# Optimization experiments

Hardware: AMD Instinct MI355X
Metric: run time of the kernel (lower is better)

## Reference

```python
"""One layer of a hybrid decoder trunk with a Griffin-style gated parallel merge of two token mixers.

Per layer:
  x = x + 0.5 * SwiGLU_1(RMSNorm(x))                          # macaron half-step FFN
  h = RMSNorm(x)
  [q_r,k_r,v_r,g_r | q_a,k_a,v_a | u_A,u_B] = h @ W_in          # ONE combined input projection
  y_A = (silu(g_r) * headRMS(Retention_chunkwise(rot(q_r), rot(k_r), v_r))) @ W_oA   # RetNet branch -> D
  y_B = DilatedAttention(q_a, k_a, v_a) @ W_oB                   # LongNet branch (NoPE) -> D
  x = x + (sigmoid(u_A) * y_A + sigmoid(u_B) * y_B) @ W_o        # gated merge, ONE output projection
  x = x + 0.5 * SwiGLU_2(RMSNorm(x))                          # macaron half-step FFN
out = RMSNorm_final(x)

Inputs: x (BATCH, SEQ, D_MODEL) float32 plus per-layer weights stacked over DEPTH.
Output: (BATCH, SEQ, D_MODEL).
"""
import jax, jax.numpy as jnp
from jax import lax
import numpy as np

D_MODEL = 4096
BATCH = 4
SEQ = 2048
DEPTH = 1

RET_HEADS = 8
RET_HEAD_DIM = 256
RET_WIDTH = RET_HEADS * RET_HEAD_DIM
RET_CHUNK = 128
ROPE_BASE = 10000.0
ATTN_GROUPS = ((128, 1), (512, 4), (2048, 16))
ATTN_HEADS_PER_GROUP = 4
ATTN_HEAD_DIM = 128
ATTN_WIDTH = len(ATTN_GROUPS) * ATTN_HEADS_PER_GROUP * ATTN_HEAD_DIM
ATTN_OUT_WIDTH = ATTN_HEADS_PER_GROUP * ATTN_HEAD_DIM
D_FF = 11008
EPS = 1e-6
NEG_INF = -1e30

IN_SIZES = (RET_WIDTH, RET_WIDTH, RET_WIDTH, RET_WIDTH,
            ATTN_WIDTH, ATTN_WIDTH, ATTN_WIDTH,
            D_MODEL, D_MODEL)
IN_WIDTH = sum(IN_SIZES)
IN_SPLITS = tuple(int(s) for s in np.cumsum(IN_SIZES)[:-1])


def rmsnorm(x, g):
    x32 = x.astype(jnp.float32)
    y = x32 * lax.rsqrt(jnp.mean(x32 * x32, axis=-1, keepdims=True) + EPS)
    return (y * g.astype(jnp.float32)).astype(x.dtype)


def swiglu(h, w_gate, w_up, w_down):
    return (jax.nn.silu(h @ w_gate) * (h @ w_up)) @ w_down


def rotary(x):
    S, d = x.shape[1], x.shape[-1]
    pos = jnp.arange(S, dtype=jnp.float32)
    inv_freq = ROPE_BASE ** (-jnp.arange(0, d, 2, dtype=jnp.float32) / d)
    ang = pos[:, None] * inv_freq[None, :]
    cos, sin = jnp.cos(ang)[None, :, None, :], jnp.sin(ang)[None, :, None, :]
    x32 = x.astype(jnp.float32)
    x1, x2 = x32[..., : d // 2], x32[..., d // 2:]
    return jnp.concatenate([x1 * cos - x2 * sin, x2 * cos + x1 * sin], axis=-1)


def retention_chunkwise(q, k, v):
    """Multi-scale retention, chunkwise recurrent form. q,k: (B,S,H,dk) f32, v: (B,S,H,dv)."""
    B_, S, H, dk = q.shape
    dv = v.shape[-1]
    C = RET_CHUNK
    nc = S // C
    log_g = jnp.log(1.0 - 2.0 ** (-5.0 - jnp.arange(H, dtype=jnp.float32)))
    idx = jnp.arange(C, dtype=jnp.float32)
    diff = idx[:, None] - idx[None, :]
    decay_in = jnp.where(diff >= 0, jnp.exp(log_g[:, None, None] * jnp.maximum(diff, 0.0)), 0.0)
    xi = jnp.exp(log_g[:, None] * (idx + 1.0))[None, None]
    zeta = jnp.exp(log_g[:, None] * (C - 1.0 - idx))
    g_chunk = jnp.exp(log_g * C)
    qc = q.astype(jnp.float32).reshape(B_, nc, C, H, dk)
    kc = k.astype(jnp.float32).reshape(B_, nc, C, H, dk) * (dk ** -0.5)
    vc = v.astype(jnp.float32).reshape(B_, nc, C, H, dv)
    scores = jnp.einsum('bnihd,bnjhd->bnhij', qc, kc) * decay_in[None, None]
    y_inner = jnp.einsum('bnhij,bnjhe->bnihe', scores, vc)
    kv = jnp.einsum('bnjhd,hj,bnjhe->bnhde', kc, zeta, vc)

    def step(R, kv_n):
        return R * g_chunk[None, :, None, None] + kv_n, R

    _, R_prev = lax.scan(step, jnp.zeros((B_, H, dk, dv), jnp.float32), jnp.moveaxis(kv, 1, 0))
    R_prev = jnp.moveaxis(R_prev, 0, 1)
    y_cross = jnp.einsum('bnihd,bnhde->bnihe', qc * jnp.moveaxis(xi, 3, 2)[..., None].squeeze(-1)[..., None] if False else qc * jnp.transpose(xi, (0, 1, 3, 2))[..., None], R_prev)
    return (y_inner + y_cross).reshape(B_, S, H, dv)


def dilated_group_attention(q, k, v, window, dilation):
    """Causal dilated sliding-window attention for one head group.
    Query t attends keys t, t-r, t-2r, ..., t-window (gathered by stride).
    q,k,v: (B,S,Hg,dh). Returns normalised output (B,S,Hg,dh) and log-denominator (B,S,Hg)."""
    B_, S, Hg, dh = q.shape
    r = dilation
    L = window // dilation
    U = S // r
    nb = -(-U // L)
    Up = nb * L

    def to_classes(t):
        t = t.astype(jnp.float32).reshape(B_, U, r, Hg, dh).transpose(0, 2, 3, 1, 4)
        t = jnp.pad(t, ((0, 0), (0, 0), (0, 0), (0, Up - U), (0, 0)))
        return t.reshape(B_, r, Hg, nb, L, dh)

    qb, kb, vb = to_classes(q), to_classes(k), to_classes(v)

    def with_prev(t):
        prev = jnp.pad(t, ((0, 0), (0, 0), (0, 0), (1, 0), (0, 0), (0, 0)))[:, :, :, :-1]
        return jnp.concatenate([prev, t], axis=4)

    kw, vw = with_prev(kb), with_prev(vb)
    s = jnp.einsum('brhnid,brhnjd->brhnij', qb, kw) * (dh ** -0.5)
    i = jnp.arange(L)[:, None]
    j = jnp.arange(2 * L)[None, :]
    dist = i + L - j
    band = (dist >= 0) & (dist <= L)
    not_before_start = (jnp.arange(nb)[:, None, None] > 0) | (j[None] >= L)
    mask = band[None] & not_before_start
    s = jnp.where(mask, s, NEG_INF)
    m = jnp.max(s, axis=-1, keepdims=True)
    p = jnp.exp(s - m)
    den = jnp.sum(p, axis=-1)
    o = jnp.einsum('brhnij,brhnjd->brhnid', p, vw) / den[..., None]
    lse = m[..., 0] + jnp.log(den)
    o = o.reshape(B_, r, Hg, Up, dh)[:, :, :, :U].transpose(0, 3, 1, 2, 4).reshape(B_, S, Hg, dh)
    lse = lse.reshape(B_, r, Hg, Up)[..., :U].transpose(0, 3, 1, 2).reshape(B_, S, Hg)
    return o, lse


def dilated_attention(q, k, v):
    """q,k,v: (B,S,ATTN_WIDTH). Head groups with (window, dilation) pairs; head i of every group
    is merged by softmax over the groups' log-denominators. Returns (B,S,ATTN_OUT_WIDTH)."""
    B_, S, _ = q.shape
    n_heads = len(ATTN_GROUPS) * ATTN_HEADS_PER_GROUP
    q = q.reshape(B_, S, n_heads, ATTN_HEAD_DIM)
    k = k.reshape(B_, S, n_heads, ATTN_HEAD_DIM)
    v = v.reshape(B_, S, n_heads, ATTN_HEAD_DIM)
    outs, lses = [], []
    for gi, (window, dilation) in enumerate(ATTN_GROUPS):
        sl = slice(gi * ATTN_HEADS_PER_GROUP, (gi + 1) * ATTN_HEADS_PER_GROUP)
        o, lse = dilated_group_attention(q[:, :, sl], k[:, :, sl], v[:, :, sl], window, dilation)
        outs.append(o)
        lses.append(lse)
    o = jnp.stack(outs, axis=0)
    alpha = jax.nn.softmax(jnp.stack(lses, axis=0), axis=0)
    y = jnp.sum(alpha[..., None] * o, axis=0)
    return y.reshape(B_, S, ATTN_OUT_WIDTH)


def head_rms(y):
    return y * lax.rsqrt(jnp.mean(y * y, axis=-1, keepdims=True) + EPS)


def setup_inputs(seed: int = 0) -> dict:
    key = jax.random.key(seed)
    ks = jax.random.split(key, 16)
    nrm = lambda k, shape, fan_in: jax.random.normal(k, shape, jnp.float32) * (fan_in ** -0.5)
    gain = lambda k: 1.0 + 0.05 * jax.random.normal(k, (DEPTH, D_MODEL), jnp.float32)
    return {
        "x": jax.random.normal(ks[0], (BATCH, SEQ, D_MODEL), jnp.float32),
        "ffn1_norm": gain(ks[1]),
        "ffn1_w_gate": nrm(ks[2], (DEPTH, D_MODEL, D_FF), D_MODEL),
        "ffn1_w_up": nrm(ks[3], (DEPTH, D_MODEL, D_FF), D_MODEL),
        "ffn1_w_down": nrm(ks[4], (DEPTH, D_FF, D_MODEL), D_FF),
        "mix_norm": gain(ks[5]),
        "w_in": nrm(ks[6], (DEPTH, D_MODEL, IN_WIDTH), D_MODEL),
        "w_out_ret": nrm(ks[7], (DEPTH, RET_WIDTH, D_MODEL), RET_WIDTH),
        "w_out_attn": nrm(ks[8], (DEPTH, ATTN_OUT_WIDTH, D_MODEL), ATTN_OUT_WIDTH),
        "w_out": nrm(ks[9], (DEPTH, D_MODEL, D_MODEL), D_MODEL),
        "ffn2_norm": gain(ks[10]),
        "ffn2_w_gate": nrm(ks[11], (DEPTH, D_MODEL, D_FF), D_MODEL),
        "ffn2_w_up": nrm(ks[12], (DEPTH, D_MODEL, D_FF), D_MODEL),
        "ffn2_w_down": nrm(ks[13], (DEPTH, D_FF, D_MODEL), D_FF),
        "final_norm": 1.0 + 0.05 * jax.random.normal(ks[14], (D_MODEL,), jnp.float32),
    }


def reference(x, ffn1_norm, ffn1_w_gate, ffn1_w_up, ffn1_w_down, mix_norm, w_in,
              w_out_ret, w_out_attn, w_out, ffn2_norm, ffn2_w_gate, ffn2_w_up, ffn2_w_down,
              final_norm):
    B_, S, _ = x.shape
    for l in range(DEPTH):
        x = x + 0.5 * swiglu(rmsnorm(x, ffn1_norm[l]), ffn1_w_gate[l], ffn1_w_up[l], ffn1_w_down[l])
        h = rmsnorm(x, mix_norm[l])
        q_r, k_r, v_r, g_r, q_a, k_a, v_a, u_ret, u_attn = jnp.split(h @ w_in[l], IN_SPLITS, axis=-1)
        q_r = rotary(q_r.reshape(B_, S, RET_HEADS, RET_HEAD_DIM))
        k_r = rotary(k_r.reshape(B_, S, RET_HEADS, RET_HEAD_DIM))
        y_ret = head_rms(retention_chunkwise(q_r, k_r, v_r.reshape(B_, S, RET_HEADS, RET_HEAD_DIM)))
        y_ret = (jax.nn.silu(g_r.astype(jnp.float32)) * y_ret.reshape(B_, S, RET_WIDTH)).astype(x.dtype)
        y_ret = y_ret @ w_out_ret[l]
        y_attn = dilated_attention(q_a, k_a, v_a).astype(x.dtype) @ w_out_attn[l]
        merged = jax.nn.sigmoid(u_ret) * y_ret + jax.nn.sigmoid(u_attn) * y_attn
        x = x + merged @ w_out[l]
        x = x + 0.5 * swiglu(rmsnorm(x, ffn2_norm[l]), ffn2_w_gate[l], ffn2_w_up[l], ffn2_w_down[l])
    return rmsnorm(x, final_norm)
```

## Files before the change

kernel.hip:

```cpp
#include <hip/hip_runtime.h>
#include <cstdio>
#include <cstdint>
namespace pg8 {
#define PG8_LAS __attribute__((address_space(3)))
typedef unsigned short bf16_t;
typedef short bf16x8 __attribute__((ext_vector_type(8)));
typedef float f32x4 __attribute__((ext_vector_type(4)));
typedef unsigned u32x4 __attribute__((ext_vector_type(4)));
constexpr int BM = 256, BK = 64, HALF = 128, HTB = HALF * BK * 2  , STAGE_BYTES = 8 * HTB, NXCD = 8, WGM = 8;

__host__ __device__ __forceinline__ int lds_byte(int r, int c) { const int st = (r >> 4) * 2 + (c >> 5), rr = r & 15, cc = c & 31, ob = rr * 64 + cc * 2; return st * 1024 + (ob ^ (((ob >> 9) & 1) << 5)); }
__host__ __device__ __forceinline__ void stage_rc(int b, int& R, int& C) { const int st = b / 1024, sb = b % 1024, swz = sb ^ (((sb >> 9) & 1) << 5); R = (st >> 1) * 16 + swz / 64; C = (st & 1) * 32 + (swz % 64) / 2; }
__host__ __device__ __forceinline__ int perm32(int rho) { const int n = rho >> 4, i = rho & 15; return 8 * (i >> 2) + 4 * n + (i & 3); }

struct Unit { int pm, pn; };
struct Gemm { const bf16_t* A; const bf16_t* Bt; int M, N, K; };

struct StaticOrder {
    int nM, nN, nwg, G, c;
    __host__ __device__ void init(int M, int N, int G_, int c_) { nM = M / BM; nN = N / BM; nwg = nM * nN; G = G_; c = c_; }
    __host__ __device__ bool next(int i, Unit& u) const {
        const long L = (long)i * G + c; if (L >= nwg) return false;
        int wgid = (int)L; { const int q = nwg / NXCD, r = nwg % NXCD, xcd = wgid % NXCD, off = wgid / NXCD; wgid = (xcd < r ? xcd * (q + 1) : r * (q + 1) + (xcd - r) * q) + off; }
        const int nig = WGM * nN, gid = wgid / nig, fm = gid * WGM, gsz = (nM - fm) < WGM ? (nM - fm) : WGM;
        u.pm = fm + ((wgid % nig) % gsz); u.pn = (wgid % nig) / gsz; return true;
    }
    __device__ __forceinline__ void a_ready(const Unit&) const {}
    __device__ __forceinline__ void done(const Unit&) const {}
};

__device__ __forceinline__ unsigned cvt_pk_bf16(float lo, float hi) { unsigned r; asm volatile("v_cvt_pk_bf16_f32 %0, %1, %2" : "=v"(r) : "v"(lo), "v"(hi)); return r; }
typedef float f32x2 __attribute__((ext_vector_type(2)));
typedef unsigned u32x2 __attribute__((ext_vector_type(2)));
__device__ __forceinline__ float sigm(float v) { return __builtin_amdgcn_rcpf(1.0f + __builtin_amdgcn_exp2f(-1.4426950408889634f * v)); }
__device__ __forceinline__ f32x4 sigm4(f32x4 v) { return (f32x4){sigm(v[0]), sigm(v[1]), sigm(v[2]), sigm(v[3])}; }
__device__ __forceinline__ f32x4 bfx4_lo(u32x4 w) { return (f32x4){__uint_as_float(w.x << 16), __uint_as_float(w.x & 0xffff0000u), __uint_as_float(w.y << 16), __uint_as_float(w.y & 0xffff0000u)}; }
__device__ __forceinline__ f32x4 bfx4_hi(u32x4 w) { return (f32x4){__uint_as_float(w.z << 16), __uint_as_float(w.z & 0xffff0000u), __uint_as_float(w.w << 16), __uint_as_float(w.w & 0xffff0000u)}; }
__device__ __forceinline__ u32x4 pack8(f32x4 a, f32x4 b) { u32x4 w; w.x = cvt_pk_bf16(a[0], a[1]); w.y = cvt_pk_bf16(a[2], a[3]); w.z = cvt_pk_bf16(b[0], b[1]); w.w = cvt_pk_bf16(b[2], b[3]); return w; }

struct EpiSwiGLU {
    static constexpr bool PERM = true, AFTER_DRAIN = false;
    bf16_t* H; int ldh; const float* rstd;
    __device__ __forceinline__ void operator()(const f32x4 (&acc)[2][2][4][2], const Unit& u, int wr, int wc, int fr, int fq) const {
        const int row0 = u.pm * BM + wr * 64 + fr, col0 = u.pn * HALF + wc * 32 + 8 * fq;
#pragma unroll
        for (int ai = 0; ai < 2; ++ai)
#pragma unroll
            for (int m = 0; m < 4; ++m) { const int row = row0 + ai * HALF + m * 16; const float rs = rstd[row];
                const f32x4 g0 = acc[ai][0][m][0] * rs, g1 = acc[ai][0][m][1] * rs, u0 = acc[ai][1][m][0] * rs, u1 = acc[ai][1][m][1] * rs;
                const f32x4 h0 = g0 * sigm4(g0) * u0, h1 = g1 * sigm4(g1) * u1;
                *(u32x4*)(H + (size_t)row * ldh + col0) = pack8(h0, h1); }
    }
};
struct EpiResid {
    static constexpr bool PERM = false, AFTER_DRAIN = false;
    const float* base; float* out; bf16_t* xb; float* part; int ldc; float scale;
    __device__ __forceinline__ void operator()(const f32x4 (&acc)[2][2][4][2], const Unit& u, int wr, int wc, int fr, int fq) const {
        const int row0 = u.pm * BM + wr * 64 + fr, col0 = u.pn * BM + wc * 32 + 4 * fq;
#pragma unroll
        for (int ai = 0; ai < 2; ++ai)
#pragma unroll
            for (int m = 0; m < 4; ++m) { const int row = row0 + ai * HALF + m * 16; const size_t off = (size_t)row * ldc + col0; float ss = 0.f;
#pragma unroll
                for (int bj = 0; bj < 2; ++bj)
#pragma unroll
                    for (int n = 0; n < 2; ++n) { const f32x4 b = *(const f32x4*)(base + off + bj * HALF + n * 16); const f32x4 v = b + acc[ai][bj][m][n] * scale;
                        *(f32x4*)(out + off + bj * HALF + n * 16) = v; ss += (v[0] * v[0] + v[1] * v[1]) + (v[2] * v[2] + v[3] * v[3]);
                        if (xb) { u32x2 w; w.x = cvt_pk_bf16(v[0], v[1]); w.y = cvt_pk_bf16(v[2], v[3]); *(u32x2*)(xb + off + bj * HALF + n * 16) = w; } }
                ss += __shfl_xor(ss, 16); ss += __shfl_xor(ss, 32);
                if (fq == 0) part[(size_t)row * 64 + u.pn * 4 + wc] = ss; }
    }
};
struct EpiInProj {
    static constexpr bool PERM = true, AFTER_DRAIN = false;
    bf16_t* P; int ldp; const float* rstd; const float* ropec; const float* ropes;
    __device__ __forceinline__ void operator()(const f32x4 (&acc)[2][2][4][2], const Unit& u, int wr, int wc, int fr, int fq) const {
        const int row0 = u.pm * BM + wr * 64 + fr, d0 = wc * 32 + 8 * fq, col0 = u.pn * BM + d0; const int pn = u.pn;
#pragma unroll
        for (int ai = 0; ai < 2; ++ai)
#pragma unroll
            for (int m = 0; m < 4; ++m) { const int row = row0 + ai * HALF + m * 16; const float rs = rstd[row];
                f32x4 a0 = acc[ai][0][m][0] * rs, a1 = acc[ai][0][m][1] * rs, b0 = acc[ai][1][m][0] * rs, b1 = acc[ai][1][m][1] * rs;
                if (pn < 16) { const int pos = row & 2047; const float* cp = ropec + pos * 128 + d0; const float* sp = ropes + pos * 128 + d0;
                    const f32x4 c0 = *(const f32x4*)cp, c1 = *(const f32x4*)(cp + 4), s0 = *(const f32x4*)sp, s1 = *(const f32x4*)(sp + 4);
                    const float sc = pn < 8 ? 1.0f : 0.0625f;
                    const f32x4 x0 = (a0 * c0 - b0 * s0) * sc, x1 = (a1 * c1 - b1 * s1) * sc, y0 = (b0 * c0 + a0 * s0) * sc, y1 = (b1 * c1 + a1 * s1) * sc;
                    a0 = x0; a1 = x1; b0 = y0; b1 = y1; }
                else if (pn < 24) { }
                else if (pn < 32) { a0 = a0 * sigm4(a0); a1 = a1 * sigm4(a1); b0 = b0 * sigm4(b0); b1 = b1 * sigm4(b1); }
                else if (pn < 38) { const float sc = 0.12751743082459868f; a0 = a0 * sc; a1 = a1 * sc; b0 = b0 * sc; b1 = b1 * sc; }
                else if (pn < 50) { }
                else { a0 = sigm4(a0); a1 = sigm4(a1); b0 = sigm4(b0); b1 = sigm4(b1); }
                bf16_t* rowp = P + (size_t)row * ldp + col0;
                *(u32x4*)rowp = pack8(a0, a1); *(u32x4*)(rowp + HALF) = pack8(b0, b1); }
    }
};
struct EpiGateB {
    static constexpr bool PERM = true, AFTER_DRAIN = false;
    const bf16_t* G; int ldg; float* T; int ldt;
    __device__ __forceinline__ void operator()(const f32x4 (&acc)[2][2][4][2], const Unit& u, int wr, int wc, int fr, int fq) const {
        const int row0 = u.pm * BM + wr * 64 + fr, col0 = u.pn * BM + wc * 32 + 8 * fq;
#pragma unroll
        for (int ai = 0; ai < 2; ++ai)
#pragma unroll
            for (int m = 0; m < 4; ++m) { const int row = row0 + ai * HALF + m * 16;
#pragma unroll
                for (int bj = 0; bj < 2; ++bj) { const u32x4 gw = *(const u32x4*)(G + (size_t)row * ldg + col0 + bj * HALF); float* tp = T + (size_t)row * ldt + col0 + bj * HALF;
                    *(f32x4*)tp = bfx4_lo(gw) * acc[ai][bj][m][0]; *(f32x4*)(tp + 4) = bfx4_hi(gw) * acc[ai][bj][m][1]; } }
    }
};
struct EpiGateA {
    static constexpr bool PERM = true, AFTER_DRAIN = false;
    const bf16_t* G; int ldg; const float* T; int ldt; bf16_t* O; int ldo;
    __device__ __forceinline__ void operator()(const f32x4 (&acc)[2][2][4][2], const Unit& u, int wr, int wc, int fr, int fq) const {
        const int row0 = u.pm * BM + wr * 64 + fr, col0 = u.pn * BM + wc * 32 + 8 * fq;
#pragma unroll
        for (int ai = 0; ai < 2; ++ai)
#pragma unroll
            for (int m = 0; m < 4; ++m) { const int row = row0 + ai * HALF + m * 16;
#pragma unroll
                for (int bj = 0; bj < 2; ++bj) { const u32x4 gw = *(const u32x4*)(G + (size_t)row * ldg + col0 + bj * HALF); const float* tp = T + (size_t)row * ldt + col0 + bj * HALF;
                    const f32x4 t0 = *(const f32x4*)tp, t1 = *(const f32x4*)(tp + 4);
                    *(u32x4*)(O + (size_t)row * ldo + col0 + bj * HALF) = pack8(bfx4_lo(gw) * acc[ai][bj][m][0] + t0, bfx4_hi(gw) * acc[ai][bj][m][1] + t1); } }
    }
};

template <class Epi, class Sched, bool ALIGN_EPI = false, bool SP2 = false>
__device__ __forceinline__ void gemm_phase(PG8_LAS unsigned char* lds, const Gemm g, const Sched& S, const Epi& E) {
    const int tid = threadIdx.x, wid = __builtin_amdgcn_readfirstlane(tid >> 6), lane = tid & 63, wr = wid >> 2, wc = wid & 3, fr = lane & 15, fq = lane >> 4;
    const int K = g.K, nt = K / BK;
    unsigned voffA[2], voffB[2];
#pragma unroll
    for (int i = 0; i < 2; ++i) { int R, C; stage_rc(tid * 16 + i * 8192, R, C); const int Rb = Epi::PERM ? ((R & ~31) + perm32(R & 31)) : R;
        voffA[i] = (unsigned)(R * K + C) * 2u; voffB[i] = (unsigned)(Rb * K + C) * 2u; }
    const size_t kstep = (size_t)(BK * 2);
    const size_t hstep = (size_t)HALF * K * 2;
    const size_t tstep = 2 * hstep;
    const unsigned ldsw = (unsigned)wid * 1024u;
    const int aoff = lds_byte(wr * 64 + fr, fq * 8), boff = lds_byte(wc * 32 + fr, fq * 8);
#define PG8_SA(b, h) (((b) * 2 + (h)) * HTB)
#define PG8_SB(b, h) ((4 + (b) * 2 + (h)) * HTB)
#define PG8_STAGE(bufoff, gbase, voff) do { _Pragma("unroll") for (int _i = 0; _i < 2; ++_i) \
        __builtin_amdgcn_global_load_lds((const unsigned*)((const char*)(gbase) + (voff)[_i]), (PG8_LAS unsigned*)(lds + (bufoff) + ldsw + _i * 8192), 16, 0, 0); } while (0)
#define PG8_LDA(dst, b, h) do { _Pragma("unroll") for (int m = 0; m < 4; ++m) _Pragma("unroll") for (int k = 0; k < 2; ++k) dst[m][k] = *(const PG8_LAS bf16x8*)(lds + PG8_SA(b, h) + aoff + m * 2048 + k * 1024); } while (0)
#define PG8_LDB(dst, b, h) do { _Pragma("unroll") for (int n = 0; n < 2; ++n) _Pragma("unroll") for (int k = 0; k < 2; ++k) dst[n][k] = *(const PG8_LAS bf16x8*)(lds + PG8_SB(b, h) + boff + n * 2048 + k * 1024); } while (0)
#define PG8_MMA(ai, bj, At, Bt) do { __builtin_amdgcn_s_setprio(1); _Pragma("unroll") for (int m = 0; m < 4; ++m) _Pragma("unroll") for (int n = 0; n < 2; ++n) _Pragma("unroll") for (int k = 0; k < 2; ++k) \
        acc[ai][bj][m][n] = __builtin_amdgcn_mfma_f32_16x16x32_bf16(Bt[n][k], At[m][k], acc[ai][bj][m][n], 0, 0, 0); __builtin_amdgcn_s_setprio(0); } while (0)
#define PG8_WAIT_V(n) asm volatile("s_waitcnt vmcnt(" #n ")" ::: "memory")
#define PG8_WAIT_L(n) asm volatile("s_waitcnt lgkmcnt(" #n ")" ::: "memory")
#define PG8_BAR __builtin_amdgcn_s_barrier()
#define PG8_SCHED __builtin_amdgcn_sched_barrier(0)
    Unit cur, nxt; int ui = 0;
    if (!S.next(0, cur)) return;
    f32x4 acc[2][2][4][2];
#pragma unroll
    for (int a = 0; a < 2; ++a)
#pragma unroll
        for (int b = 0; b < 2; ++b)
#pragma unroll
            for (int m = 0; m < 4; ++m)
#pragma unroll
                for (int n = 0; n < 2; ++n) acc[a][b][m][n] = (f32x4){0.f, 0.f, 0.f, 0.f};
    bf16x8 At[4][2], B0[2][2], B1[2][2];
    const char* cA = (const char*)g.A + (size_t)cur.pm * tstep; const char* cB = (const char*)g.Bt + (size_t)cur.pn * tstep;
    S.a_ready(cur);
    if constexpr (SP2) {
        PG8_STAGE(PG8_SB(0, 0), cB, voffB); PG8_STAGE(PG8_SB(0, 1), cB + hstep, voffB); PG8_STAGE(PG8_SA(0, 0), cA, voffA); PG8_STAGE(PG8_SA(0, 1), cA + hstep, voffA);
        if (wr == 1) PG8_BAR;
        PG8_WAIT_V(2); PG8_BAR;
        PG8_STAGE(PG8_SB(1, 0), cB + kstep, voffB); PG8_STAGE(PG8_SA(1, 0), cA + kstep, voffA); PG8_STAGE(PG8_SB(1, 1), cB + hstep + kstep, voffB);
        PG8_WAIT_V(6); PG8_BAR;
    } else {
        PG8_STAGE(PG8_SB(0, 0), cB, voffB); PG8_STAGE(PG8_SA(0, 0), cA, voffA); PG8_STAGE(PG8_SB(0, 1), cB + hstep, voffB); PG8_STAGE(PG8_SA(0, 1), cA + hstep, voffA);
        if (wr == 1) PG8_BAR;
        PG8_WAIT_V(4); PG8_BAR;
        PG8_STAGE(PG8_SB(1, 0), cB + kstep, voffB); PG8_STAGE(PG8_SA(1, 0), cA + kstep, voffA); PG8_STAGE(PG8_SB(1, 1), cB + hstep + kstep, voffB);
        PG8_WAIT_V(6); PG8_BAR;
    }
    for (;;) {
        const bool has_next = S.next(ui + 1, nxt);
        const char* nA = has_next ? (const char*)g.A + (size_t)nxt.pm * tstep : cA; const char* nB = has_next ? (const char*)g.Bt + (size_t)nxt.pn * tstep : cB;
        for (int t = 0; t < nt; t += 2) {
            const bool last = (t == nt - 2);
            const char* a1 = cA + (size_t)(t + 1) * kstep;
            const char* a2 = last ? nA : cA + (size_t)(t + 2) * kstep; const char* b2 = last ? nB : cB + (size_t)(t + 2) * kstep;
            const char* a3 = a2 + kstep; const char* b3 = b2 + kstep;
            if (last && has_next) S.a_ready(nxt);
            if constexpr (SP2) {
            PG8_LDB(B0, 0, 0); PG8_LDB(B1, 0, 1); PG8_SCHED; PG8_LDA(At, 0, 0); PG8_STAGE(PG8_SA(1, 1), a1 + hstep, voffA);
            PG8_WAIT_V(8); PG8_WAIT_L(0); PG8_BAR; PG8_MMA(0, 0, At, B0); PG8_MMA(0, 1, At, B1); PG8_BAR; PG8_SCHED;
            PG8_LDA(At, 0, 1); PG8_STAGE(PG8_SB(0, 0), b2, voffB); PG8_STAGE(PG8_SB(0, 1), b2 + hstep, voffB); PG8_STAGE(PG8_SA(0, 0), a2, voffA);
            PG8_WAIT_V(8); PG8_WAIT_L(0); PG8_BAR; PG8_MMA(1, 0, At, B0); PG8_MMA(1, 1, At, B1); PG8_BAR; PG8_SCHED;
            PG8_LDB(B0, 1, 0); PG8_LDB(B1, 1, 1); PG8_SCHED; PG8_LDA(At, 1, 0); PG8_STAGE(PG8_SA(0, 1), a2 + hstep, voffA);
            PG8_WAIT_V(8); PG8_WAIT_L(0); PG8_BAR; PG8_MMA(0, 0, At, B0); PG8_MMA(0, 1, At, B1); PG8_BAR; PG8_SCHED;
            PG8_LDA(At, 1, 1); PG8_STAGE(PG8_SB(1, 0), b3, voffB); PG8_STAGE(PG8_SB(1, 1), b3 + hstep, voffB); PG8_STAGE(PG8_SA(1, 0), a3, voffA);
            PG8_WAIT_V(8); PG8_WAIT_L(0); PG8_BAR; PG8_MMA(1, 0, At, B0); PG8_MMA(1, 1, At, B1); PG8_BAR; PG8_SCHED;
            } else {
            PG8_LDB(B0, 0, 0); PG8_SCHED; PG8_LDA(At, 0, 0); PG8_STAGE(PG8_SA(1, 1), a1 + hstep, voffA);
            PG8_WAIT_L(8); PG8_BAR; PG8_WAIT_L(0); PG8_MMA(0, 0, At, B0); PG8_BAR; PG8_SCHED;
            PG8_LDB(B1, 0, 1); PG8_STAGE(PG8_SB(0, 0), b2, voffB);
            PG8_BAR; PG8_WAIT_L(0); PG8_MMA(0, 1, At, B1); PG8_BAR;
            PG8_LDA(At, 0, 1); PG8_STAGE(PG8_SA(0, 0), a2, voffA);
            PG8_BAR; PG8_WAIT_L(0); PG8_MMA(1, 0, At, B0); PG8_BAR; PG8_SCHED;
            PG8_STAGE(PG8_SB(0, 1), b2 + hstep, voffB);
            PG8_WAIT_V(6); PG8_BAR; PG8_MMA(1, 1, At, B1); PG8_BAR;
            PG8_LDB(B0, 1, 0); PG8_SCHED; PG8_LDA(At, 1, 0); PG8_STAGE(PG8_SA(0, 1), a2 + hstep, voffA);
            PG8_WAIT_L(8); PG8_BAR; PG8_WAIT_L(0); PG8_MMA(0, 0, At, B0); PG8_BAR; PG8_SCHED;
            PG8_LDB(B1, 1, 1); PG8_STAGE(PG8_SB(1, 0), b3, voffB);
            PG8_BAR; PG8_WAIT_L(0); PG8_MMA(0, 1, At, B1); PG8_BAR;
            PG8_LDA(At, 1, 1); PG8_STAGE(PG8_SA(1, 0), a3, voffA);
            PG8_BAR; PG8_WAIT_L(0); PG8_MMA(1, 0, At, B0); PG8_BAR; PG8_SCHED;
            PG8_STAGE(PG8_SB(1, 1), b3 + hstep, voffB);
            PG8_WAIT_V(6); PG8_BAR; PG8_MMA(1, 1, At, B1); PG8_BAR;
            }
        }
        if constexpr (ALIGN_EPI) { if (wr == 0) PG8_BAR; }
        if constexpr (!Epi::AFTER_DRAIN) { E(acc, cur, wr, wc, fr, fq); S.done(cur); }
        if (!has_next) break;
#pragma unroll
        for (int a = 0; a < 2; ++a)
#pragma unroll
            for (int b = 0; b < 2; ++b)
#pragma unroll
                for (int m = 0; m < 4; ++m)
#pragma unroll
                    for (int n = 0; n < 2; ++n) acc[a][b][m][n] = (f32x4){0.f, 0.f, 0.f, 0.f};
        cur = nxt; cA = nA; cB = nB; ++ui;
        if constexpr (ALIGN_EPI) { if (wr == 1) PG8_BAR; }
    }
    PG8_WAIT_V(0);
    if constexpr (!ALIGN_EPI) { if (wr == 0) PG8_BAR; }
    PG8_BAR;
    if constexpr (Epi::AFTER_DRAIN) { E.fused(acc, cur, wr, wc, fr, fq, lds, wid, lane); S.done(cur); }
#undef PG8_SA
#undef PG8_SB
#undef PG8_STAGE
#undef PG8_LDA
#undef PG8_LDB
#undef PG8_MMA
#undef PG8_WAIT_V
#undef PG8_WAIT_L
#undef PG8_BAR
#undef PG8_SCHED
}
}
constexpr int NWAVES = 8;
#ifndef MK_PER_PHASE
#define MK_PER_PHASE 0
#endif
#ifndef MK_NAIVE_MIX
#define MK_NAIVE_MIX 0
#endif
constexpr int N_PHASES = 13;

constexpr int BATCH = 4, SEQ = 2048, DM = 4096, M = BATCH * SEQ, DFF = 11008, NGU = 2 * DFF;
constexpr int RW = 2048, RH = 8, RD = 256, AW = 1536, AHT = 12, AD = 128, AOW = 512, NIN = 20992;
constexpr int C_QR = 0, C_KR = 2048, C_VR = 4096, C_GR = 6144, C_QA = 8192, C_KA = 9728, C_VA = 11264, C_UA = 12800, C_UB = 16896;
constexpr float EPS = 1e-6f;

constexpr size_t MiB = 1u << 20;
constexpr size_t WS_CTL = 0, CTL_ZERO_BYTES = 1 * MiB;
constexpr size_t WS_ROPEC = 2 * MiB, WS_ROPES = 3 * MiB;
constexpr size_t WS_RSTD = 4 * MiB;
constexpr size_t WS_PART = 5 * MiB;
constexpr size_t WS_LSE = 7 * MiB;
constexpr size_t WS_WGU1 = 8 * MiB, WS_WD1 = WS_WGU1 + 172 * MiB, WS_WIN = WS_WD1 + 86 * MiB, WS_WOA = WS_WIN + 164 * MiB, WS_WOB = WS_WOA + 16 * MiB,
                 WS_WO = WS_WOB + 4 * MiB, WS_WGU2 = WS_WO + 32 * MiB, WS_WD2 = WS_WGU2 + 172 * MiB;
constexpr size_t WS_XB = WS_WD2 + 86 * MiB;
constexpr size_t WS_P = WS_XB + 64 * MiB;
constexpr size_t WS_H = WS_P;
constexpr size_t WS_YR = WS_P + 328 * MiB;
constexpr size_t WS_OB = WS_YR + 32 * MiB;
constexpr size_t WS_YB = WS_OB + 24 * MiB;
constexpr size_t WS_T = WS_YB + 8 * MiB;
constexpr size_t WS_MG = WS_T + 128 * MiB;
constexpr size_t WS_END = WS_MG + 64 * MiB;
static_assert((size_t)NGU * DM * 2 == 172 * MiB && (size_t)DM * DFF * 2 == 86 * MiB && (size_t)NIN * DM * 2 == 164 * MiB && (size_t)M * NIN * 2 == 328 * MiB && (size_t)M * DFF * 2 == 172 * MiB, "d_ws map");
constexpr int CW_TMO = 0, CW_CODE = 1;
constexpr int CW_BAR = 4096;

constexpr int RING_OFF = 0, RING_BYTES = 131072;
constexpr int LDSCTL_OFF = 139264, MISC_OFF = LDSCTL_OFF + 320;
constexpr int LDS_BYTES = 147456;
static_assert(MISC_OFF + 128 <= LDS_BYTES, "LDS map");

#define GAS __attribute__((address_space(1)))
#define LAS __attribute__((address_space(3)))
typedef unsigned short bf16;
typedef unsigned v4u __attribute__((ext_vector_type(4)));
typedef unsigned v2u __attribute__((ext_vector_type(2)));
typedef float f32x4 __attribute__((ext_vector_type(4)));
typedef short bf16x8 __attribute__((ext_vector_type(8)));
typedef GAS unsigned gu32;
typedef GAS unsigned long long gu64;
#define RLX_AGENT __ATOMIC_RELAXED, __HIP_MEMORY_SCOPE_AGENT
#define LDS_WAIT() asm volatile("s_waitcnt lgkmcnt(0)" ::: "memory")
#define VM_WAIT() asm volatile("s_waitcnt vmcnt(0)" ::: "memory")
__device__ __forceinline__ unsigned f2bf(float f) { unsigned u = __builtin_bit_cast(unsigned, f); return (u + 0x7fffu + ((u >> 16) & 1u)) >> 16; }
__device__ __forceinline__ unsigned pk2(float lo, float hi) { return f2bf(lo) | (f2bf(hi) << 16); }
__device__ __forceinline__ float bf2f(bf16 h) { return __uint_as_float((unsigned)h << 16); }
__device__ __forceinline__ float bflo(unsigned w) { return __uint_as_float(w << 16); }
__device__ __forceinline__ float bfhi(unsigned w) { return __uint_as_float(w & 0xffff0000u); }

#define XB_TMO      128
#define XB_XCNT(j)  (256  + 64 * (j))
#define XB_XSUB(j)  (1280 + 64 * (j))
#define XB_XGEN(j)  (2304 + 64 * (j))
#define XB_TOP      3328
#define XB_TOPGEN   3392
#define XCD_BAR_WORDS 3456
#define XB_SPIN_CAP (1u << 18)

__device__ __forceinline__ unsigned xb_ld(unsigned* p)              { return __hip_atomic_load(p, __ATOMIC_RELAXED, __HIP_MEMORY_SCOPE_AGENT); }
__device__ __forceinline__ unsigned xb_add(unsigned* p, unsigned v) { return __hip_atomic_fetch_add(p, v, __ATOMIC_RELAXED, __HIP_MEMORY_SCOPE_AGENT); }
__device__ __forceinline__ unsigned xb_xcc_id() { return (unsigned)__builtin_amdgcn_s_getreg((3 << 11) | 20) & 0xFu; }
#define XB_SPIN(cond, bar) do { unsigned _sp = 0; while (cond) { __builtin_amdgcn_s_sleep(1); \
    if ((++_sp & 255u) == 0u) { if (xb_ld(&(bar)[XB_TMO])) break; if (_sp > XB_SPIN_CAP) { atomicAdd(&(bar)[XB_TMO], 1u); break; } } } } while (0)

struct XcdBarrier {
    unsigned* bar; unsigned x;
    volatile LAS unsigned* st;
};

__device__ __forceinline__ XcdBarrier xcd_barrier_post(unsigned* bar, volatile LAS unsigned* st) {
    XcdBarrier b; b.bar = bar; b.x = xb_xcc_id(); b.st = st;
    if (threadIdx.x == 0) (void)xb_add(&bar[XB_XCNT(b.x)], 1u);
    return b;
}
__device__ __forceinline__ void xcd_barrier_complete(unsigned* bar, unsigned x, unsigned& nloc, unsigned& nx) {
    const unsigned G = gridDim.x * gridDim.y * gridDim.z;
    unsigned sum, cnt, mine, sp = 0u;
    for (;;) {
        sum = 0u; cnt = 0u; mine = 0u;
#pragma unroll
        for (unsigned j = 0; j < 16; ++j) { const unsigned c = xb_ld(&bar[XB_XCNT(j)]); sum += c; cnt += (c > 0u) ? 1u : 0u; mine = (j == x) ? c : mine; }
        if (sum == G) break;
        __builtin_amdgcn_s_sleep(1);
        if ((++sp & 255u) == 0u) { if (xb_ld(&bar[XB_TMO])) break; if (sp > XB_SPIN_CAP) { atomicAdd(&bar[XB_TMO], 1u); break; } }
    }
    nloc = mine > 0u ? mine : 1u; nx = cnt > 0u ? cnt : 1u;
}

__device__ __forceinline__ void xcd_barrier(const XcdBarrier& b) {
    asm volatile("s_waitcnt vmcnt(0)" ::: "memory");
    __syncthreads();
    if (threadIdx.x == 0) {
        unsigned* bar = b.bar;
        __builtin_amdgcn_s_waitcnt(0);
        unsigned nloc = b.st[0], nx = b.st[1];
        if (nloc == 0u) { xcd_barrier_complete(bar, b.x, nloc, nx); b.st[0] = nloc; b.st[1] = nx; }
        const unsigned old = xb_add(&bar[XB_XSUB(b.x)], 1u);
        const unsigned gen = old / nloc;
        if (old + 1u == (gen + 1u) * nloc) {
            __builtin_amdgcn_fence(__ATOMIC_RELEASE, "agent");
            asm volatile("s_waitcnt vmcnt(0)" ::: "memory");
            const unsigned og = xb_add(&bar[XB_TOP], 1u);
            const unsigned tg = og / nx;
            if (og + 1u == (tg + 1u) * nx) xb_add(&bar[XB_TOPGEN], 1u);
            else XB_SPIN(xb_ld(&bar[XB_TOPGEN]) == tg, bar);
            __builtin_amdgcn_fence(__ATOMIC_ACQUIRE, "agent");
            xb_add(&bar[XB_XGEN(b.x)], 1u);
            asm volatile("s_waitcnt vmcnt(0)" ::: "memory");
        } else {
            XB_SPIN(xb_ld(&bar[XB_XGEN(b.x)]) == gen, bar);
            __builtin_amdgcn_fence(__ATOMIC_ACQUIRE, "agent");
            asm volatile("s_waitcnt vmcnt(0)" ::: "memory");
        }
    }
    __syncthreads();
}
struct Frame {
    LAS unsigned char* lds;
    volatile LAS unsigned* MISC;
    gu32* ctl;
    int tid, lane, wave;
    int vcu, G;
};
__device__ __forceinline__ float wave_sum(float v) {
#pragma unroll
    for (int o = 1; o < 64; o <<= 1) v += __shfl_xor(v, o);
    return v;
}
__device__ __forceinline__ float wave_max(float v) {
#pragma unroll
    for (int o = 1; o < 64; o <<= 1) v = fmaxf(v, __shfl_xor(v, o));
    return v;
}

__device__ __forceinline__ void conv_item(const float* W, int K, int N, const float* gain, bf16* WT, int drow0, int k0, int n0, LAS float* scr, int lane) {
    const int kr = lane >> 4, c4 = lane & 15;
    f32x4 v[16];
#pragma unroll
    for (int i = 0; i < 16; ++i) v[i] = *(const GAS f32x4*)(W + (size_t)(k0 + 4 * i + kr) * N + n0 + 4 * c4);
#pragma unroll
    for (int i = 0; i < 16; ++i) { const int k = 4 * i + kr; *(LAS f32x4*)(scr + k * 64 + ((4 * c4) ^ (((k >> 3) & 7) << 2))) = v[i]; }
    LDS_WAIT(); asm volatile("" ::: "memory");
    const int c = lane & 7;
    f32x4 g0 = (f32x4){1.f, 1.f, 1.f, 1.f}, g1 = g0;
    if (gain) { g0 = *(const GAS f32x4*)(gain + k0 + 8 * c); g1 = *(const GAS f32x4*)(gain + k0 + 8 * c + 4); }
#pragma unroll
    for (int j = 0; j < 8; ++j) { const int n = (lane >> 3) + 8 * j; const LAS float* s = scr + (8 * c) * 64 + (n ^ (c << 2));
        v4u o; o.x = pk2(s[0 * 64] * g0[0], s[1 * 64] * g0[1]); o.y = pk2(s[2 * 64] * g0[2], s[3 * 64] * g0[3]); o.z = pk2(s[4 * 64] * g1[0], s[5 * 64] * g1[1]); o.w = pk2(s[6 * 64] * g1[2], s[7 * 64] * g1[3]);
        *(GAS v4u*)(WT + (size_t)(drow0 + n) * K + k0 + 8 * c) = o; }
    LDS_WAIT(); asm volatile("" ::: "memory");
}
template <int MODE> __device__ __forceinline__ void conv_matrix(Frame& F, const float* W, int K, int N, const float* gain, bf16* WT, int& base) {
    const int gw = F.vcu * NWAVES + F.wave, NGW = F.G * NWAVES; LAS float* scr = (LAS float*)(F.lds + RING_OFF + F.wave * 16384);
    const int nblk = N / 64, nitems = (K / 64) * nblk;
    int it = gw - (base % NGW); if (it < 0) it += NGW;
    for (; it < nitems; it += NGW) { const int kb = it / nblk, nb = it % nblk, n0 = nb * 64;
        const int drow0 = MODE == 0 ? n0 : (256 * (n0 >> 7) + (n0 & 127) + (MODE == 2 ? 128 : 0));
        conv_item(W, K, N, gain, WT, drow0, kb * 64, n0, scr, F.lane); }
    base += nitems;
}
__device__ __forceinline__ void row_to_bf16_rstd(const float* xrow, bf16* orow, float* rstd_out, int lane) {
    const GAS f32x4* xr = (const GAS f32x4*)xrow + lane;
    f32x4 v[16]; float s = 0.f;
#pragma unroll
    for (int j = 0; j < 16; ++j) { v[j] = xr[64 * j]; s += (v[j].x * v[j].x + v[j].y * v[j].y) + (v[j].z * v[j].z + v[j].w * v[j].w); }
    const float tot = wave_sum(s);
    GAS v2u* o8 = (GAS v2u*)orow + lane;
#pragma unroll
    for (int j = 0; j < 16; ++j) { v2u w; w.x = pk2(v[j].x, v[j].y); w.y = pk2(v[j].z, v[j].w); o8[64 * j] = w; }
    if (lane == 0) *rstd_out = 1.0f / sqrtf(tot * (1.0f / DM) + EPS);
}
struct Ptrs {
    const float* in[15]; float* out; unsigned char* ws;
};
__device__ __forceinline__ void p0_prologue(Frame& F, const Ptrs& A) {
    unsigned char* ws = A.ws;
    int base = 0;
    conv_matrix<1>(F, A.in[2], DM, DFF, A.in[1], (bf16*)(ws + WS_WGU1), base);
    conv_matrix<2>(F, A.in[3], DM, DFF, A.in[1], (bf16*)(ws + WS_WGU1), base);
    conv_matrix<0>(F, A.in[4], DFF, DM, nullptr, (bf16*)(ws + WS_WD1), base);
    conv_matrix<0>(F, A.in[6], DM, NIN, A.in[5], (bf16*)(ws + WS_WIN), base);
    conv_matrix<0>(F, A.in[7], RW, DM, nullptr, (bf16*)(ws + WS_WOA), base);
    conv_matrix<0>(F, A.in[8], AOW, DM, nullptr, (bf16*)(ws + WS_WOB), base);
    conv_matrix<0>(F, A.in[9], DM, DM, nullptr, (bf16*)(ws + WS_WO), base);
    conv_matrix<1>(F, A.in[11], DM, DFF, A.in[10], (bf16*)(ws + WS_WGU2), base);
    conv_matrix<2>(F, A.in[12], DM, DFF, A.in[10], (bf16*)(ws + WS_WGU2), base);
    conv_matrix<0>(F, A.in[13], DFF, DM, nullptr, (bf16*)(ws + WS_WD2), base);
    const int gw = F.vcu * NWAVES + F.wave, NGW = F.G * NWAVES;
    for (int m = gw; m < M; m += NGW) row_to_bf16_rstd(A.in[0] + (size_t)m * DM, (bf16*)(ws + WS_XB) + (size_t)m * DM, (float*)(ws + WS_RSTD) + m, F.lane);
    float* rc = (float*)(ws + WS_ROPEC); float* rsn = (float*)(ws + WS_ROPES);
    for (int e = blockIdx.x * (NWAVES * 64) + F.tid; e < SEQ * 128; e += F.G * NWAVES * 64) { const int pos = e >> 7, i = e & 127;
        double p = 1.0, b = 0.930572040929699;
#pragma unroll
        for (int bit = 0; bit < 7; ++bit) { if ((i >> bit) & 1) p *= b; b *= b; }
        const float ang = (float)pos * (float)p;
        double t = (double)ang * 0.15915494309189535; t -= __builtin_rint(t);
        const float r = (float)(t * 6.283185307179586);
        rc[e] = cosf(r); rsn[e] = sinf(r); }
}
__device__ __forceinline__ void reduce_rstd(Frame& F, const float* part, float* rstd) {
    const int gw = F.vcu * NWAVES + F.wave, NGW = F.G * NWAVES;
    for (int m = gw; m < M; m += NGW) { const float tot = wave_sum(part[(size_t)m * 64 + F.lane]); if (F.lane == 0) rstd[m] = 1.0f / sqrtf(tot * (1.0f / DM) + EPS); }
}
__device__ __forceinline__ void final_norm(Frame& F, float* out, const float* part, const float* gain) {
    const int gw = F.vcu * NWAVES + F.wave, NGW = F.G * NWAVES;
    for (int m = gw; m < M; m += NGW) { const float tot = wave_sum(part[(size_t)m * 64 + F.lane]); const float rs = 1.0f / sqrtf(tot * (1.0f / DM) + EPS);
        GAS f32x4* xr = (GAS f32x4*)(out + (size_t)m * DM) + F.lane; const GAS f32x4* gr = (const GAS f32x4*)gain + F.lane;
        f32x4 v[16];
#pragma unroll
        for (int j = 0; j < 16; ++j) v[j] = xr[64 * j];
#pragma unroll
        for (int j = 0; j < 16; ++j) xr[64 * j] = v[j] * rs * gr[64 * j]; }
}

__device__ __forceinline__ void naive_attn(Frame& F, const bf16* P, bf16* YB) {
    LAS float* qf = (LAS float*)(F.lds);
    LAS float* sc = qf + 384;
    LAS float* red = sc + 400;
    const int t = F.tid;
    for (int uidx = blockIdx.x; uidx < M * 4; uidx += F.G) {
        const int row = uidx >> 2, hi = uidx & 3, b = row >> 11, s = row & 2047;
        if (t < 384) { const int g = t >> 7, d = t & 127; qf[t] = bf2f(P[(size_t)row * NIN + C_QA + (4 * g + hi) * 128 + d]); }
        __syncthreads();
        if (t < 387) { const int g = t / 129, kk = t % 129, r = g == 0 ? 1 : (g == 1 ? 4 : 16), pos = s - kk * r; float a = -1e30f;
            if (pos >= 0) { const bf16* kp = P + (size_t)(b * SEQ + pos) * NIN + C_KA + (4 * g + hi) * 128; a = 0.f;
                for (int d = 0; d < 128; ++d) a += qf[g * 128 + d] * bf2f(kp[d]); }
            sc[t] = a; }
        __syncthreads();
        float mx = -1e30f; for (int k = 0; k < 387; ++k) mx = fmaxf(mx, sc[k]);
        float den = 0.f; for (int k = 0; k < 387; ++k) den += __builtin_amdgcn_exp2f(sc[k] - mx);
        { const int d = t & 127, part = t >> 7; float y = 0.f;
          for (int k = part * 97; k < (part + 1) * 97 && k < 387; ++k) { const int g = k / 129, kk = k % 129, r = g == 0 ? 1 : (g == 1 ? 4 : 16), pos = s - kk * r;
              if (pos >= 0) y += __builtin_amdgcn_exp2f(sc[k] - mx) * bf2f(P[(size_t)(b * SEQ + pos) * NIN + C_VA + (4 * g + hi) * 128 + d]); }
          red[part * 128 + d] = y; }
        __syncthreads();
        if (t < 128) { const float y = (red[t] + red[128 + t]) + (red[256 + t] + red[384 + t]); YB[(size_t)row * AOW + hi * 128 + t] = (bf16)f2bf(y / den); }
        __syncthreads();
    }
}
__device__ __forceinline__ void naive_ret(Frame& F, const bf16* P, bf16* YR) {
    LAS float* qf = (LAS float*)(F.lds);
    LAS float* sc = qf + 256;
    LAS float* red = sc + 2048;
    LAS float* wsum = red + 512;
    const int t = F.tid;
    for (int uidx = blockIdx.x; uidx < M * RH; uidx += F.G) {
        const int row = uidx >> 3, h = uidx & 7, b = row >> 11, s = row & 2047;
        const float l2g = __builtin_log2f(1.0f - __builtin_amdgcn_exp2f(-5.0f - (float)h));
        if (t < 256) qf[t] = bf2f(P[(size_t)row * NIN + C_QR + h * 256 + t]);
        __syncthreads();
        for (int j = t; j <= s; j += 512) { const bf16* kp = P + (size_t)(b * SEQ + j) * NIN + C_KR + h * 256; float a = 0.f;
            for (int d = 0; d < 256; ++d) a += qf[d] * bf2f(kp[d]);
            sc[j] = a * __builtin_amdgcn_exp2f(l2g * (float)(s - j)); }
        __syncthreads();
        { const int e = t & 255, half = t >> 8; float o = 0.f; const bf16* vp = P + (size_t)(b * SEQ) * NIN + C_VR + h * 256 + e;
          for (int j = half; j <= s; j += 2) o += sc[j] * bf2f(vp[(size_t)j * NIN]);
          red[half * 256 + e] = o; }
        __syncthreads();
        float o = 0.f, ss = 0.f;
        if (t < 256) { o = red[t] + red[256 + t]; ss = o * o; }
        ss = wave_sum(ss); if (F.lane == 0) wsum[F.wave] = ss;
        __syncthreads();
        if (t < 256) { const float tot = (wsum[0] + wsum[1]) + (wsum[2] + wsum[3]); const float rs = 1.0f / sqrtf(tot * (1.0f / 256.0f) + EPS);
            const float gt = bf2f(P[(size_t)row * NIN + C_GR + h * 256 + t]);
            YR[(size_t)row * RW + h * 256 + t] = (bf16)f2bf(gt * (o * rs)); }
        __syncthreads();
    }
}
typedef short v4i16_t __attribute__((ext_vector_type(4)));
__device__ __forceinline__ bf16x8 tr_pair(const LAS unsigned char* p0, const LAS unsigned char* p1) {
    const v4i16_t lo = __builtin_amdgcn_ds_read_tr16_b64_v4i16((LAS v4i16_t*)p0), hi = __builtin_amdgcn_ds_read_tr16_b64_v4i16((LAS v4i16_t*)p1);
    return __builtin_shufflevector(lo, hi, 0, 1, 2, 3, 4, 5, 6, 7);
}
template <int D> __device__ __forceinline__ void tile_load(v4u (&r)[D / 64], const bf16* base, size_t stride, int tid) {
    constexpr int PPR = D / 8;
#pragma unroll
    for (int i = 0; i < D / 64; ++i) { const int p = tid + 512 * i, row = p / PPR, c16 = p % PPR; r[i] = *(const GAS v4u*)(base + (size_t)row * stride + c16 * 8); }
}
template <int D, int STR> __device__ __forceinline__ void tile_store(LAS unsigned char* buf, const v4u (&r)[D / 64], int tid) {
    constexpr int PPR = D / 8;
#pragma unroll
    for (int i = 0; i < D / 64; ++i) { const int p = tid + 512 * i, row = p / PPR, c16 = p % PPR; *(LAS v4u*)(buf + row * STR + c16 * 16) = r[i]; }
}
template <int DK, int KSTR> __device__ __forceinline__ void st_compute(f32x4 (&st)[4], const LAS unsigned char* Kb, const bf16x8 (&qf)[DK / 32], int lane) {
    const LAS unsigned char* kp = Kb + (lane & 15) * KSTR + (lane >> 4) * 16;
#pragma unroll
    for (int kg = 0; kg < 4; ++kg) { f32x4 a = (f32x4){0.f, 0.f, 0.f, 0.f};
#pragma unroll
        for (int ks = 0; ks < DK / 32; ++ks) a = __builtin_amdgcn_mfma_f32_16x16x32_bf16(*(const LAS bf16x8*)(kp + kg * 16 * KSTR + ks * 64), qf[ks], a, 0, 0, 0);
        st[kg] = a; }
}
template <int DV, int VSTR> __device__ __forceinline__ void pv_compute(f32x4 (&of)[DV / 16], const LAS unsigned char* Vb, const f32x4 (&p)[4], int lane) {
    const LAS unsigned char* vp = Vb + (4 * (lane >> 4) + ((lane & 15) >> 2)) * VSTR + (lane & 3) * 8;
#pragma unroll
    for (int s = 0; s < 2; ++s) { v4u w; w.x = pg8::cvt_pk_bf16(p[2 * s][0], p[2 * s][1]); w.y = pg8::cvt_pk_bf16(p[2 * s][2], p[2 * s][3]); w.z = pg8::cvt_pk_bf16(p[2 * s + 1][0], p[2 * s + 1][1]); w.w = pg8::cvt_pk_bf16(p[2 * s + 1][2], p[2 * s + 1][3]);
        const bf16x8 pf = __builtin_bit_cast(bf16x8, w);
#pragma unroll
        for (int dvg = 0; dvg < DV / 16; ++dvg) { const LAS unsigned char* a0 = vp + (32 * s) * VSTR + dvg * 32;
            of[dvg] = __builtin_amdgcn_mfma_f32_16x16x32_bf16(tr_pair(a0, a0 + 16 * VSTR), pf, of[dvg], 0, 0, 0); } }
}
constexpr int MIX_LDS_BYTES = 2 * (64 * (2 * 256 + 16) + 64 * (2 * 256 + 32));

__device__ __forceinline__ void ret_unit(Frame& F, const bf16* P, bf16* YR, int b, int h, int n) {
    constexpr int KSTR = 2 * RD + 16, VSTR = 2 * RD + 32, KBUF = 64 * KSTR, BUF = KBUF + 64 * VSTR;
    const int lane = F.lane, w = F.wave, kr = lane & 15, quad = lane >> 4, tid = F.tid;
    const float l2g = __builtin_log2f(1.0f - __builtin_amdgcn_exp2f(-5.0f - (float)h));
    const size_t rowq = (size_t)b * SEQ + 128 * n + 16 * w + kr;
    const bf16* kbase = P + (size_t)b * SEQ * NIN + C_KR + h * RD; const bf16* vbase = P + (size_t)b * SEQ * NIN + C_VR + h * RD;
    bf16x8 qf[RD / 32];
#pragma unroll
    for (int ks = 0; ks < RD / 32; ++ks) qf[ks] = *(const GAS bf16x8*)(P + rowq * NIN + C_QR + h * RD + 32 * ks + 8 * quad);
    f32x4 of[RD / 16];
#pragma unroll
    for (int i = 0; i < RD / 16; ++i) of[i] = (f32x4){0.f, 0.f, 0.f, 0.f};
    const int nsc = 2 * (n + 1); const float qi = (float)(128 * n + 16 * w + kr);
    v4u rk[RD / 64], rv[RD / 64];
    tile_load<RD>(rk, kbase, NIN, tid); tile_load<RD>(rv, vbase, NIN, tid);
    tile_store<RD, KSTR>(F.lds, rk, tid); tile_store<RD, VSTR>(F.lds + KBUF, rv, tid);
    __syncthreads();
    for (int sc = 0; sc < nsc; ++sc) {
        const LAS unsigned char* Kb = F.lds + (sc & 1) * BUF; LAS unsigned char* Nb = F.lds + ((sc + 1) & 1) * BUF;
        const bool more = sc + 1 < nsc;
        if (more) { tile_load<RD>(rk, kbase + (size_t)(64 * (sc + 1)) * NIN, NIN, tid); tile_load<RD>(rv, vbase + (size_t)(64 * (sc + 1)) * NIN, NIN, tid); }
        f32x4 st[4];
        st_compute<RD, KSTR>(st, Kb, qf, lane);
        const float d0 = qi - (float)(64 * sc + 4 * quad);
#pragma unroll
        for (int kg = 0; kg < 4; ++kg)
#pragma unroll
            for (int r = 0; r < 4; ++r) { const float d = d0 - (float)(16 * kg + r); st[kg][r] = d >= 0.f ? st[kg][r] * __builtin_amdgcn_exp2f(l2g * d) : 0.f; }
        pv_compute<RD, VSTR>(of, Kb + KBUF, st, lane);
        if (more) { tile_store<RD, KSTR>(Nb, rk, tid); tile_store<RD, VSTR>(Nb + KBUF, rv, tid); }
        __syncthreads();
    }
    float ss = 0.f;
#pragma unroll
    for (int i = 0; i < RD / 16; ++i) ss += (of[i][0] * of[i][0] + of[i][1] * of[i][1]) + (of[i][2] * of[i][2] + of[i][3] * of[i][3]);
    ss += __shfl_xor(ss, 16); ss += __shfl_xor(ss, 32);
    const float rs = 1.0f / sqrtf(ss * (1.0f / RD) + EPS);
    const bf16* gp = P + rowq * NIN + C_GR + h * RD + 4 * quad; bf16* yp = YR + rowq * RW + h * RD + 4 * quad;
#pragma unroll
    for (int i = 0; i < RD / 16; ++i) { const v2u gw = *(const GAS v2u*)(gp + 16 * i);
        v2u o; o.x = pg8::cvt_pk_bf16(bflo(gw.x) * (of[i][0] * rs), bfhi(gw.x) * (of[i][1] * rs)); o.y = pg8::cvt_pk_bf16(bflo(gw.y) * (of[i][2] * rs), bfhi(gw.y) * (of[i][3] * rs));
        *(GAS v2u*)(yp + 16 * i) = o; }
}
__device__ __forceinline__ void ret_phase(Frame& F, const bf16* P, bf16* YR) {
    for (int up = blockIdx.x; up < BATCH * RH * 8; up += F.G) { const int np = up & 7, h = (up >> 3) & 7, b = up >> 6;
        ret_unit(F, P, YR, b, h, 15 - np); ret_unit(F, P, YR, b, h, np); }
}
__device__ __forceinline__ void attn_unit(Frame& F, const bf16* P, bf16* OB, float* LSE, int b, int g, int hi, int c, int n) {
    constexpr int KSTR = 2 * AD + 16, VSTR = 2 * AD + 32, KBUF = 64 * KSTR, BUF = KBUF + 64 * VSTR;
    const int lane = F.lane, w = F.wave, kr = lane & 15, quad = lane >> 4, tid = F.tid;
    const int r = g == 0 ? 1 : (g == 1 ? 4 : 16), hd = 4 * g + hi;
    const int uq = 128 * n + 16 * w + kr;
    const size_t rowq = (size_t)b * SEQ + (size_t)uq * r + c;
    const int ub0 = n > 0 ? 128 * (n - 1) : 0;
    const size_t kstride = (size_t)r * NIN;
    const bf16* kbase = P + ((size_t)b * SEQ + (size_t)ub0 * r + c) * NIN + C_KA + hd * AD; const bf16* vbase = kbase + (C_VA - C_KA);
    bf16x8 qf[AD / 32];
#pragma unroll
    for (int ks = 0; ks < AD / 32; ++ks) qf[ks] = *(const GAS bf16x8*)(P + rowq * NIN + C_QA + hd * AD + 32 * ks + 8 * quad);
    f32x4 of[AD / 16];
#pragma unroll
    for (int i = 0; i < AD / 16; ++i) of[i] = (f32x4){0.f, 0.f, 0.f, 0.f};
    float mrun = -1e30f, den = 0.f;
    const int nsc = n > 0 ? 4 : 2;
    v4u rk[AD / 64], rv[AD / 64];
    tile_load<AD>(rk, kbase, kstride, tid); tile_load<AD>(rv, vbase, kstride, tid);
    tile_store<AD, KSTR>(F.lds, rk, tid); tile_store<AD, VSTR>(F.lds + KBUF, rv, tid);
    __syncthreads();
    for (int sc = 0; sc < nsc; ++sc) {
        const LAS unsigned char* Kb = F.lds + (sc & 1) * BUF; LAS unsigned char* Nb = F.lds + ((sc + 1) & 1) * BUF;
        const bool more = sc + 1 < nsc;
        if (more) { tile_load<AD>(rk, kbase + (size_t)(64 * (sc + 1)) * kstride, kstride, tid); tile_load<AD>(rv, vbase + (size_t)(64 * (sc + 1)) * kstride, kstride, tid); }
        f32x4 st[4];
        st_compute<AD, KSTR>(st, Kb, qf, lane);
        const int dq = uq - (ub0 + 64 * sc + 4 * quad);
        float mx = -1e30f;
#pragma unroll
        for (int kg = 0; kg < 4; ++kg)
#pragma unroll
            for (int q = 0; q < 4; ++q) { const int d = dq - (16 * kg + q); const bool ok = d >= 0 && d <= 128; st[kg][q] = ok ? st[kg][q] : -1e30f; mx = fmaxf(mx, st[kg][q]); }
        mx = fmaxf(mx, __shfl_xor(mx, 16)); mx = fmaxf(mx, __shfl_xor(mx, 32));
        const float mnew = fmaxf(mrun, mx), alpha = __builtin_amdgcn_exp2f(mrun - mnew); mrun = mnew;
        float rsum = 0.f;
#pragma unroll
        for (int kg = 0; kg < 4; ++kg)
#pragma unroll
            for (int q = 0; q < 4; ++q) { const float pv = st[kg][q] > -1e29f ? __builtin_amdgcn_exp2f(st[kg][q] - mnew) : 0.f; st[kg][q] = pv; rsum += pv; }
        rsum += __shfl_xor(rsum, 16); rsum += __shfl_xor(rsum, 32);
        den = den * alpha + rsum;
#pragma unroll
        for (int i = 0; i < AD / 16; ++i) of[i] = of[i] * alpha;
        pv_compute<AD, VSTR>(of, Kb + KBUF, st, lane);
        if (more) { tile_store<AD, KSTR>(Nb, rk, tid); tile_store<AD, VSTR>(Nb + KBUF, rv, tid); }
        __syncthreads();
    }
    const float inv = 1.0f / den;
    bf16* op = OB + rowq * AW + hd * AD + 4 * quad;
#pragma unroll
    for (int i = 0; i < AD / 16; ++i) { v2u o; o.x = pg8::cvt_pk_bf16(of[i][0] * inv, of[i][1] * inv); o.y = pg8::cvt_pk_bf16(of[i][2] * inv, of[i][3] * inv); *(GAS v2u*)(op + 16 * i) = o; }
    if (quad == 0) LSE[rowq * AHT + hd] = mrun + __builtin_log2f(den);
}
__device__ __forceinline__ void attn_phase(Frame& F, const bf16* P, bf16* OB, float* LSE) {
    for (int u = blockIdx.x; u < 768; u += F.G) { const int g = u >> 8, v = u & 255, b = v >> 6, hi = (v >> 4) & 3, x = v & 15;
        const int c = g == 0 ? 0 : (g == 1 ? (x >> 2) : x), n = g == 0 ? x : (g == 1 ? (x & 3) : 0);
        attn_unit(F, P, OB, LSE, b, g, hi, c, n); }
}
__device__ __forceinline__ void attn_merge(Frame& F, const bf16* OB, const float* LSE, bf16* YB) {
    for (int e = blockIdx.x * (NWAVES * 64) + F.tid; e < M * 4 * 16; e += F.G * NWAVES * 64) { const int row = e >> 6, hi = (e >> 4) & 3, ch = e & 15;
        const float l0 = LSE[row * AHT + hi], l1 = LSE[row * AHT + 4 + hi], l2 = LSE[row * AHT + 8 + hi], mx = fmaxf(l0, fmaxf(l1, l2));
        float w0 = __builtin_amdgcn_exp2f(l0 - mx), w1 = __builtin_amdgcn_exp2f(l1 - mx), w2 = __builtin_amdgcn_exp2f(l2 - mx); const float inv = 1.0f / (w0 + w1 + w2); w0 *= inv; w1 *= inv; w2 *= inv;
        const bf16* op = OB + (size_t)row * AW + hi * AD + ch * 8;
        const v4u a = *(const GAS v4u*)op, bq = *(const GAS v4u*)(op + 4 * AD), cq = *(const GAS v4u*)(op + 8 * AD);
        v4u o;
        o.x = pg8::cvt_pk_bf16(w0 * bflo(a.x) + w1 * bflo(bq.x) + w2 * bflo(cq.x), w0 * bfhi(a.x) + w1 * bfhi(bq.x) + w2 * bfhi(cq.x));
        o.y = pg8::cvt_pk_bf16(w0 * bflo(a.y) + w1 * bflo(bq.y) + w2 * bflo(cq.y), w0 * bfhi(a.y) + w1 * bfhi(bq.y) + w2 * bfhi(cq.y));
        o.z = pg8::cvt_pk_bf16(w0 * bflo(a.z) + w1 * bflo(bq.z) + w2 * bflo(cq.z), w0 * bfhi(a.z) + w1 * bfhi(bq.z) + w2 * bfhi(cq.z));
        o.w = pg8::cvt_pk_bf16(w0 * bflo(a.w) + w1 * bflo(bq.w) + w2 * bflo(cq.w), w0 * bfhi(a.w) + w1 * bfhi(bq.w) + w2 * bfhi(cq.w));
        *(GAS v4u*)(YB + (size_t)row * AOW + hi * AD + ch * 8) = o; }
}
struct Args { Ptrs p; int ph_lo, ph_hi; };
__global__ void __launch_bounds__(NWAVES * 64, 2) mk_fwd(Args args) {
    extern __shared__ __attribute__((aligned(16))) unsigned char lds[];
    Frame F;
    F.lds = (LAS unsigned char*)lds;
    F.MISC = (volatile LAS unsigned*)(F.lds + MISC_OFF);
    F.tid = threadIdx.x; F.lane = F.tid & 63; F.wave = __builtin_amdgcn_readfirstlane(F.tid >> 6);
    F.G = gridDim.x; { const int bx = blockIdx.x; F.vcu = (F.G % 8 == 0) ? (bx % 8) * (F.G / 8) + bx / 8 : bx; }
    unsigned char* ws = args.p.ws;
    F.ctl = (gu32*)(ws + WS_CTL);
    for (int u = F.tid; u < (LDS_BYTES - LDSCTL_OFF) / 4; u += NWAVES * 64) ((LAS unsigned*)(F.lds + LDSCTL_OFF))[u] = 0u;
    __syncthreads();
#if MK_PER_PHASE
#define GRID_BAR() do { } while (0)
#else
    XcdBarrier bar = xcd_barrier_post((unsigned*)(F.ctl + CW_BAR), F.MISC + 8);
#define GRID_BAR() xcd_barrier(bar)
#endif
    const int lo = args.ph_lo, hi = args.ph_hi;
#define IN(k) (lo <= (k) && (k) < hi)
#define SEAM(k) do { if (IN(k) && IN((k) + 1)) GRID_BAR(); } while (0)
    const float* x = args.p.in[0]; float* out = args.p.out;
    bf16* XB = (bf16*)(ws + WS_XB); bf16* HB = (bf16*)(ws + WS_H); bf16* PB = (bf16*)(ws + WS_P); bf16* YR = (bf16*)(ws + WS_YR); bf16* OB = (bf16*)(ws + WS_OB); bf16* YB = (bf16*)(ws + WS_YB);
    bf16* MG = (bf16*)(ws + WS_MG); float* TB = (float*)(ws + WS_T); float* rstd = (float*)(ws + WS_RSTD); float* part = (float*)(ws + WS_PART); float* lse = (float*)(ws + WS_LSE);
    const float* ropec = (const float*)(ws + WS_ROPEC); const float* ropes = (const float*)(ws + WS_ROPES);
    (void)OB; (void)lse;

    if (IN(0)) { p0_prologue(F, args.p); } SEAM(0);
    if (IN(1)) { pg8::Gemm g{XB, (const bf16*)(ws + WS_WGU1), M, NGU, DM}; pg8::StaticOrder S; S.init(M, NGU, F.G, (int)blockIdx.x);
        pg8::EpiSwiGLU E{HB, DFF, rstd};
        pg8::gemm_phase<pg8::EpiSwiGLU, pg8::StaticOrder, true, true>(F.lds + RING_OFF, g, S, E); } SEAM(1);
    if (IN(2)) { pg8::Gemm g{HB, (const bf16*)(ws + WS_WD1), M, DM, DFF}; pg8::StaticOrder S; S.init(M, DM, F.G, (int)blockIdx.x);
        pg8::EpiResid E{x, out, XB, part, DM, 0.5f};
        pg8::gemm_phase<pg8::EpiResid, pg8::StaticOrder, true, true>(F.lds + RING_OFF, g, S, E); } SEAM(2);
    if (IN(3)) { reduce_rstd(F, part, rstd + M); } SEAM(3);
    if (IN(4)) { pg8::Gemm g{XB, (const bf16*)(ws + WS_WIN), M, NIN, DM}; pg8::StaticOrder S; S.init(M, NIN, F.G, (int)blockIdx.x);
        pg8::EpiInProj E{PB, NIN, rstd + M, ropec, ropes};
        pg8::gemm_phase<pg8::EpiInProj, pg8::StaticOrder, true, true>(F.lds + RING_OFF, g, S, E); } SEAM(4);
    if (IN(5)) {
#if MK_NAIVE_MIX
        naive_attn(F, PB, YB);
#else
        attn_phase(F, PB, OB, lse);
#endif
    } SEAM(5);
    if (IN(6)) {
#if MK_NAIVE_MIX
        naive_ret(F, PB, YR);
#else
        ret_phase(F, PB, YR); attn_merge(F, OB, lse, YB);
#endif
    } SEAM(6);
    if (IN(7)) {
        { pg8::Gemm g{YB, (const bf16*)(ws + WS_WOB), M, DM, AOW}; pg8::StaticOrder S; S.init(M, DM, F.G, (int)blockIdx.x);
          pg8::EpiGateB E{PB + C_UB, NIN, TB, DM};
          pg8::gemm_phase<pg8::EpiGateB, pg8::StaticOrder, true, true>(F.lds + RING_OFF, g, S, E); }
        { pg8::Gemm g{YR, (const bf16*)(ws + WS_WOA), M, DM, RW}; pg8::StaticOrder S; S.init(M, DM, F.G, (int)blockIdx.x);
          pg8::EpiGateA E{PB + C_UA, NIN, TB, DM, MG, DM};
          pg8::gemm_phase<pg8::EpiGateA, pg8::StaticOrder, true, true>(F.lds + RING_OFF, g, S, E); }
    } SEAM(7);
    if (IN(8)) { pg8::Gemm g{MG, (const bf16*)(ws + WS_WO), M, DM, DM}; pg8::StaticOrder S; S.init(M, DM, F.G, (int)blockIdx.x);
        pg8::EpiResid E{out, out, XB, part, DM, 1.0f};
        pg8::gemm_phase<pg8::EpiResid, pg8::StaticOrder, true, true>(F.lds + RING_OFF, g, S, E); } SEAM(8);
    if (IN(9)) { reduce_rstd(F, part, rstd + 2 * M); } SEAM(9);
    if (IN(10)) { pg8::Gemm g{XB, (const bf16*)(ws + WS_WGU2), M, NGU, DM}; pg8::StaticOrder S; S.init(M, NGU, F.G, (int)blockIdx.x);
        pg8::EpiSwiGLU E{HB, DFF, rstd + 2 * M};
        pg8::gemm_phase<pg8::EpiSwiGLU, pg8::StaticOrder, true, true>(F.lds + RING_OFF, g, S, E); } SEAM(10);
    if (IN(11)) { pg8::Gemm g{HB, (const bf16*)(ws + WS_WD2), M, DM, DFF}; pg8::StaticOrder S; S.init(M, DM, F.G, (int)blockIdx.x);
        pg8::EpiResid E{out, out, nullptr, part, DM, 0.5f};
        pg8::gemm_phase<pg8::EpiResid, pg8::StaticOrder, true, true>(F.lds + RING_OFF, g, S, E); } SEAM(11);
    if (IN(12)) { final_norm(F, out, part, args.p.in[14]); }
#undef IN
#undef SEAM
}

extern "C" void kernel_launch(void* const* d_in, const int* in_sizes, int n_in, void* d_out, int out_size, void* d_ws, size_t ws_size, hipStream_t stream) {
    static int grid = 0;
    if (grid == 0) {
        if (n_in != 15 || in_sizes[0] != M * DM || out_size != M * DM || ws_size < WS_END) { fprintf(stderr, "kernel_launch: unexpected shapes / workspace (n_in %d, in0 %d, out %d, ws %zu, need %zu); nothing launched\n", n_in, n_in > 0 ? in_sizes[0] : -1, out_size, ws_size, (size_t)WS_END); grid = -1; return; }
        int dev = 0, cus = 0, per_cu = 0;
        if (hipGetDevice(&dev) != hipSuccess || hipDeviceGetAttribute(&cus, hipDeviceAttributeMultiprocessorCount, dev) != hipSuccess) { grid = -1; return; }
        if (hipFuncSetAttribute((const void*)mk_fwd, hipFuncAttributeMaxDynamicSharedMemorySize, LDS_BYTES) != hipSuccess) { fprintf(stderr, "kernel_launch: hipFuncSetAttribute failed\n"); grid = -1; return; }
        if (hipOccupancyMaxActiveBlocksPerMultiprocessor(&per_cu, (const void*)mk_fwd, NWAVES * 64, LDS_BYTES) != hipSuccess || per_cu < 1)
            fprintf(stderr, "kernel_launch: note: occupancy query reports %d workgroups per CU\n", per_cu);
        (void)hipGetLastError();
        grid = cus;
    }
    if (grid < 0) return;
    if (hipMemsetAsync((char*)d_ws + WS_CTL, 0, CTL_ZERO_BYTES, stream) != hipSuccess) { fprintf(stderr, "kernel_launch: hipMemsetAsync failed\n"); return; }
    Args a{};
    for (int i = 0; i < 15; ++i) a.p.in[i] = (const float*)d_in[i];
    a.p.out = (float*)d_out; a.p.ws = (unsigned char*)d_ws;
#if MK_PER_PHASE
    for (int li = 0; li < N_PHASES; ++li) { a.ph_lo = li; a.ph_hi = li + 1;
        hipLaunchKernelGGL(mk_fwd, dim3(grid), dim3(NWAVES * 64), LDS_BYTES, stream, a);
        const hipError_t le = hipPeekAtLastError(); if (le != hipSuccess) { fprintf(stderr, "kernel_launch: launch %d failed: %s\n", li, hipGetErrorName(le)); break; } }
#else
    a.ph_lo = 0; a.ph_hi = N_PHASES;
    hipLaunchKernelGGL(mk_fwd, dim3(grid), dim3(NWAVES * 64), LDS_BYTES, stream, a);
    const hipError_t le = hipPeekAtLastError(); if (le != hipSuccess) fprintf(stderr, "kernel_launch: launch failed: %s\n", hipGetErrorName(le));
#endif
}
```

Before: 5.908 ms.

## Store GEMM operands in 256x64 tiled layout and defer weight conversions into GEMM tails

```diff
diff --git a/kernel.hip b/kernel.hip
--- a/kernel.hip
+++ b/kernel.hip
@@ -32,6 +32,7 @@
 __device__ __forceinline__ unsigned cvt_pk_bf16(float lo, float hi) { unsigned r; asm volatile("v_cvt_pk_bf16_f32 %0, %1, %2" : "=v"(r) : "v"(lo), "v"(hi)); return r; }
 typedef float f32x2 __attribute__((ext_vector_type(2)));
 typedef unsigned u32x2 __attribute__((ext_vector_type(2)));
+__host__ __device__ __forceinline__ size_t tofs(int r, int k, int K) { return ((size_t)(r >> 8) * (size_t)(K >> 6) + (size_t)(k >> 6)) * 16384 + (size_t)((r & 255) * 64 + (k & 63)); }
 __device__ __forceinline__ float sigm(float v) { return __builtin_amdgcn_rcpf(1.0f + __builtin_amdgcn_exp2f(-1.4426950408889634f * v)); }
 __device__ __forceinline__ f32x4 sigm4(f32x4 v) { return (f32x4){sigm(v[0]), sigm(v[1]), sigm(v[2]), sigm(v[3])}; }
 __device__ __forceinline__ f32x4 bfx4_lo(u32x4 w) { return (f32x4){__uint_as_float(w.x << 16), __uint_as_float(w.x & 0xffff0000u), __uint_as_float(w.y << 16), __uint_as_float(w.y & 0xffff0000u)}; }
@@ -49,7 +50,7 @@
             for (int m = 0; m < 4; ++m) { const int row = row0 + ai * HALF + m * 16; const float rs = rstd[row];
                 const f32x4 g0 = acc[ai][0][m][0] * rs, g1 = acc[ai][0][m][1] * rs, u0 = acc[ai][1][m][0] * rs, u1 = acc[ai][1][m][1] * rs;
                 const f32x4 h0 = g0 * sigm4(g0) * u0, h1 = g1 * sigm4(g1) * u1;
-                *(u32x4*)(H + (size_t)row * ldh + col0) = pack8(h0, h1); }
+                *(u32x4*)(H + tofs(row, col0, ldh)) = pack8(h0, h1); }
     }
 };
 struct EpiResid {
@@ -66,7 +67,7 @@
 #pragma unroll
                     for (int n = 0; n < 2; ++n) { const f32x4 b = *(const f32x4*)(base + off + bj * HALF + n * 16); const f32x4 v = b + acc[ai][bj][m][n] * scale;
                         *(f32x4*)(out + off + bj * HALF + n * 16) = v; ss += (v[0] * v[0] + v[1] * v[1]) + (v[2] * v[2] + v[3] * v[3]);
-                        if (xb) { u32x2 w; w.x = cvt_pk_bf16(v[0], v[1]); w.y = cvt_pk_bf16(v[2], v[3]); *(u32x2*)(xb + off + bj * HALF + n * 16) = w; } }
+                        if (xb) { u32x2 w; w.x = cvt_pk_bf16(v[0], v[1]); w.y = cvt_pk_bf16(v[2], v[3]); *(u32x2*)(xb + tofs(row, col0 + bj * HALF + n * 16, ldc)) = w; } }
                 ss += __shfl_xor(ss, 16); ss += __shfl_xor(ss, 32);
                 if (fq == 0) part[(size_t)row * 64 + u.pn * 4 + wc] = ss; }
     }
@@ -121,7 +122,24 @@
 #pragma unroll
                 for (int bj = 0; bj < 2; ++bj) { const u32x4 gw = *(const u32x4*)(G + (size_t)row * ldg + col0 + bj * HALF); const float* tp = T + (size_t)row * ldt + col0 + bj * HALF;
                     const f32x4 t0 = *(const f32x4*)tp, t1 = *(const f32x4*)(tp + 4);
-                    *(u32x4*)(O + (size_t)row * ldo + col0 + bj * HALF) = pack8(bfx4_lo(gw) * acc[ai][bj][m][0] + t0, bfx4_hi(gw) * acc[ai][bj][m][1] + t1); } }
+                    *(u32x4*)(O + tofs(row, col0 + bj * HALF, ldo)) = pack8(bfx4_lo(gw) * acc[ai][bj][m][0] + t0, bfx4_hi(gw) * acc[ai][bj][m][1] + t1); } }
+    }
+};
+
+struct EpiNull {
+    static constexpr bool PERM = true, AFTER_DRAIN = false;
+    float* sink;
+    __device__ __forceinline__ void operator()(const f32x4 (&acc)[2][2][4][2], const Unit& u, int wr, int wc, int fr, int fq) const {
+        f32x4 s = (f32x4){0.f, 0.f, 0.f, 0.f};
+#pragma unroll
+        for (int ai = 0; ai < 2; ++ai)
+#pragma unroll
+            for (int bj = 0; bj < 2; ++bj)
+#pragma unroll
+                for (int m = 0; m < 4; ++m)
+#pragma unroll
+                    for (int n = 0; n < 2; ++n) s += acc[ai][bj][m][n];
+        if ((s[0] + s[1]) + (s[2] + s[3]) == 12345.678f) sink[u.pm * 16 + u.pn] = s[0];
     }
 };
 
@@ -132,10 +150,10 @@
     unsigned voffA[2], voffB[2];
 #pragma unroll
     for (int i = 0; i < 2; ++i) { int R, C; stage_rc(tid * 16 + i * 8192, R, C); const int Rb = Epi::PERM ? ((R & ~31) + perm32(R & 31)) : R;
-        voffA[i] = (unsigned)(R * K + C) * 2u; voffB[i] = (unsigned)(Rb * K + C) * 2u; }
-    const size_t kstep = (size_t)(BK * 2);
-    const size_t hstep = (size_t)HALF * K * 2;
-    const size_t tstep = 2 * hstep;
+        voffA[i] = (unsigned)(R * BK + C) * 2u; voffB[i] = (unsigned)(Rb * BK + C) * 2u; }
+    const size_t kstep = (size_t)(BM * BK * 2);
+    const size_t hstep = (size_t)HALF * BK * 2;
+    const size_t tstep = (size_t)BM * K * 2;
     const unsigned ldsw = (unsigned)wid * 1024u;
     const int aoff = lds_byte(wr * 64 + fr, fq * 8), boff = lds_byte(wc * 32 + fr, fq * 8);
 #define PG8_SA(b, h) (((b) * 2 + (h)) * HTB)
@@ -251,6 +269,12 @@
 #ifndef MK_NAIVE_MIX
 #define MK_NAIVE_MIX 0
 #endif
+#ifndef MK_REPEAT_PHASE
+#define MK_REPEAT_PHASE -1
+#endif
+#ifndef MK_NULL_PROBE
+#define MK_NULL_PROBE 0
+#endif
 constexpr int N_PHASES = 13;
 
 constexpr int BATCH = 4, SEQ = 2048, DM = 4096, M = BATCH * SEQ, DFF = 11008, NGU = 2 * DFF;
@@ -391,7 +415,7 @@
     const int kr = lane >> 4, c4 = lane & 15;
     f32x4 v[16];
 #pragma unroll
-    for (int i = 0; i < 16; ++i) v[i] = *(const GAS f32x4*)(W + (size_t)(k0 + 4 * i + kr) * N + n0 + 4 * c4);
+    for (int i = 0; i < 16; ++i) v[i] = __builtin_nontemporal_load((const GAS f32x4*)(W + (size_t)(k0 + 4 * i + kr) * N + n0 + 4 * c4));
 #pragma unroll
     for (int i = 0; i < 16; ++i) { const int k = 4 * i + kr; *(LAS f32x4*)(scr + k * 64 + ((4 * c4) ^ (((k >> 3) & 7) << 2))) = v[i]; }
     LDS_WAIT(); asm volatile("" ::: "memory");
@@ -401,27 +425,26 @@
 #pragma unroll
     for (int j = 0; j < 8; ++j) { const int n = (lane >> 3) + 8 * j; const LAS float* s = scr + (8 * c) * 64 + (n ^ (c << 2));
         v4u o; o.x = pk2(s[0 * 64] * g0[0], s[1 * 64] * g0[1]); o.y = pk2(s[2 * 64] * g0[2], s[3 * 64] * g0[3]); o.z = pk2(s[4 * 64] * g1[0], s[5 * 64] * g1[1]); o.w = pk2(s[6 * 64] * g1[2], s[7 * 64] * g1[3]);
-        *(GAS v4u*)(WT + (size_t)(drow0 + n) * K + k0 + 8 * c) = o; }
+        *(GAS v4u*)(WT + pg8::tofs(drow0 + n, k0 + 8 * c, K)) = o; }
     LDS_WAIT(); asm volatile("" ::: "memory");
 }
-template <int MODE> __device__ __forceinline__ void conv_matrix(Frame& F, const float* W, int K, int N, const float* gain, bf16* WT, int& base) {
-    const int gw = F.vcu * NWAVES + F.wave, NGW = F.G * NWAVES; LAS float* scr = (LAS float*)(F.lds + RING_OFF + F.wave * 16384);
+template <int MODE> __device__ __forceinline__ void conv_matrix(Frame& F, const float* W, int K, int N, const float* gain, bf16* WT, int& base, int wk, int NW) {
+    LAS float* scr = (LAS float*)(F.lds + RING_OFF + F.wave * 16384);
     const int nblk = N / 64, nitems = (K / 64) * nblk;
-    int it = gw - (base % NGW); if (it < 0) it += NGW;
-    for (; it < nitems; it += NGW) { const int kb = it / nblk, nb = it % nblk, n0 = nb * 64;
+    int it = wk - (base % NW); if (it < 0) it += NW;
+    for (; it < nitems; it += NW) { const int kb = it / nblk, nb = it % nblk, n0 = nb * 64;
         const int drow0 = MODE == 0 ? n0 : (256 * (n0 >> 7) + (n0 & 127) + (MODE == 2 ? 128 : 0));
         conv_item(W, K, N, gain, WT, drow0, kb * 64, n0, scr, F.lane); }
     base += nitems;
 }
-__device__ __forceinline__ void row_to_bf16_rstd(const float* xrow, bf16* orow, float* rstd_out, int lane) {
+__device__ __forceinline__ void row_to_bf16_rstd(const float* xrow, bf16* XBt, int m, float* rstd_out, int lane) {
     const GAS f32x4* xr = (const GAS f32x4*)xrow + lane;
     f32x4 v[16]; float s = 0.f;
 #pragma unroll
     for (int j = 0; j < 16; ++j) { v[j] = xr[64 * j]; s += (v[j].x * v[j].x + v[j].y * v[j].y) + (v[j].z * v[j].z + v[j].w * v[j].w); }
     const float tot = wave_sum(s);
-    GAS v2u* o8 = (GAS v2u*)orow + lane;
-#pragma unroll
-    for (int j = 0; j < 16; ++j) { v2u w; w.x = pk2(v[j].x, v[j].y); w.y = pk2(v[j].z, v[j].w); o8[64 * j] = w; }
+#pragma unroll
+    for (int j = 0; j < 16; ++j) { v2u w; w.x = pk2(v[j].x, v[j].y); w.y = pk2(v[j].z, v[j].w); *(GAS v2u*)(XBt + pg8::tofs(m, 256 * j + 4 * lane, DM)) = w; }
     if (lane == 0) *rstd_out = 1.0f / sqrtf(tot * (1.0f / DM) + EPS);
 }
 struct Ptrs {
@@ -429,19 +452,12 @@
 };
 __device__ __forceinline__ void p0_prologue(Frame& F, const Ptrs& A) {
     unsigned char* ws = A.ws;
-    int base = 0;
-    conv_matrix<1>(F, A.in[2], DM, DFF, A.in[1], (bf16*)(ws + WS_WGU1), base);
-    conv_matrix<2>(F, A.in[3], DM, DFF, A.in[1], (bf16*)(ws + WS_WGU1), base);
-    conv_matrix<0>(F, A.in[4], DFF, DM, nullptr, (bf16*)(ws + WS_WD1), base);
-    conv_matrix<0>(F, A.in[6], DM, NIN, A.in[5], (bf16*)(ws + WS_WIN), base);
-    conv_matrix<0>(F, A.in[7], RW, DM, nullptr, (bf16*)(ws + WS_WOA), base);
-    conv_matrix<0>(F, A.in[8], AOW, DM, nullptr, (bf16*)(ws + WS_WOB), base);
-    conv_matrix<0>(F, A.in[9], DM, DM, nullptr, (bf16*)(ws + WS_WO), base);
-    conv_matrix<1>(F, A.in[11], DM, DFF, A.in[10], (bf16*)(ws + WS_WGU2), base);
-    conv_matrix<2>(F, A.in[12], DM, DFF, A.in[10], (bf16*)(ws + WS_WGU2), base);
-    conv_matrix<0>(F, A.in[13], DFF, DM, nullptr, (bf16*)(ws + WS_WD2), base);
+    int base = 0; const int wk0 = F.vcu * NWAVES + F.wave, NW0 = F.G * NWAVES;
+    conv_matrix<1>(F, A.in[2], DM, DFF, A.in[1], (bf16*)(ws + WS_WGU1), base, wk0, NW0);
+    conv_matrix<2>(F, A.in[3], DM, DFF, A.in[1], (bf16*)(ws + WS_WGU1), base, wk0, NW0);
+    conv_matrix<0>(F, A.in[6], DM, NIN, A.in[5], (bf16*)(ws + WS_WIN), base, wk0, NW0);
     const int gw = F.vcu * NWAVES + F.wave, NGW = F.G * NWAVES;
-    for (int m = gw; m < M; m += NGW) row_to_bf16_rstd(A.in[0] + (size_t)m * DM, (bf16*)(ws + WS_XB) + (size_t)m * DM, (float*)(ws + WS_RSTD) + m, F.lane);
+    for (int m = gw; m < M; m += NGW) row_to_bf16_rstd(A.in[0] + (size_t)m * DM, (bf16*)(ws + WS_XB), m, (float*)(ws + WS_RSTD) + m, F.lane);
     float* rc = (float*)(ws + WS_ROPEC); float* rsn = (float*)(ws + WS_ROPES);
     for (int e = blockIdx.x * (NWAVES * 64) + F.tid; e < SEQ * 128; e += F.G * NWAVES * 64) { const int pos = e >> 7, i = e & 127;
         double p = 1.0, b = 0.930572040929699;
@@ -451,6 +467,17 @@
         double t = (double)ang * 0.15915494309189535; t -= __builtin_rint(t);
         const float r = (float)(t * 6.283185307179586);
         rc[e] = cosf(r); rsn[e] = sinf(r); }
+}
+template <int JOB> __device__ __forceinline__ void tail_convert(Frame& F, const Ptrs& A, int first) {
+    if ((int)blockIdx.x < first) return;
+    unsigned char* ws = A.ws; int base = 0; const int wk = ((int)blockIdx.x - first) * NWAVES + F.wave, NW = (F.G - first) * NWAVES;
+    if (JOB == 1) conv_matrix<0>(F, A.in[4], DFF, DM, nullptr, (bf16*)(ws + WS_WD1), base, wk, NW);
+    if (JOB == 2) { conv_matrix<0>(F, A.in[7], RW, DM, nullptr, (bf16*)(ws + WS_WOA), base, wk, NW);
+        conv_matrix<0>(F, A.in[8], AOW, DM, nullptr, (bf16*)(ws + WS_WOB), base, wk, NW);
+        conv_matrix<0>(F, A.in[9], DM, DM, nullptr, (bf16*)(ws + WS_WO), base, wk, NW);
+        conv_matrix<1>(F, A.in[11], DM, DFF, A.in[10], (bf16*)(ws + WS_WGU2), base, wk, NW);
+        conv_matrix<2>(F, A.in[12], DM, DFF, A.in[10], (bf16*)(ws + WS_WGU2), base, wk, NW); }
+    if (JOB == 3) conv_matrix<0>(F, A.in[13], DFF, DM, nullptr, (bf16*)(ws + WS_WD2), base, wk, NW);
 }
 __device__ __forceinline__ void reduce_rstd(Frame& F, const float* part, float* rstd) {
     const int gw = F.vcu * NWAVES + F.wave, NGW = F.G * NWAVES;
@@ -488,7 +515,7 @@
               if (pos >= 0) y += __builtin_amdgcn_exp2f(sc[k] - mx) * bf2f(P[(size_t)(b * SEQ + pos) * NIN + C_VA + (4 * g + hi) * 128 + d]); }
           red[part * 128 + d] = y; }
         __syncthreads();
-        if (t < 128) { const float y = (red[t] + red[128 + t]) + (red[256 + t] + red[384 + t]); YB[(size_t)row * AOW + hi * 128 + t] = (bf16)f2bf(y / den); }
+        if (t < 128) { const float y = (red[t] + red[128 + t]) + (red[256 + t] + red[384 + t]); YB[pg8::tofs(row, hi * 128 + t, AOW)] = (bf16)f2bf(y / den); }
         __syncthreads();
     }
 }
@@ -517,7 +544,7 @@
         __syncthreads();
         if (t < 256) { const float tot = (wsum[0] + wsum[1]) + (wsum[2] + wsum[3]); const float rs = 1.0f / sqrtf(tot * (1.0f / 256.0f) + EPS);
             const float gt = bf2f(P[(size_t)row * NIN + C_GR + h * 256 + t]);
-            YR[(size_t)row * RW + h * 256 + t] = (bf16)f2bf(gt * (o * rs)); }
+            YR[pg8::tofs(row, h * 256 + t, RW)] = (bf16)f2bf(gt * (o * rs)); }
         __syncthreads();
     }
 }
@@ -592,11 +619,11 @@
     for (int i = 0; i < RD / 16; ++i) ss += (of[i][0] * of[i][0] + of[i][1] * of[i][1]) + (of[i][2] * of[i][2] + of[i][3] * of[i][3]);
     ss += __shfl_xor(ss, 16); ss += __shfl_xor(ss, 32);
     const float rs = 1.0f / sqrtf(ss * (1.0f / RD) + EPS);
-    const bf16* gp = P + rowq * NIN + C_GR + h * RD + 4 * quad; bf16* yp = YR + rowq * RW + h * RD + 4 * quad;
+    const bf16* gp = P + rowq * NIN + C_GR + h * RD + 4 * quad;
 #pragma unroll
     for (int i = 0; i < RD / 16; ++i) { const v2u gw = *(const GAS v2u*)(gp + 16 * i);
         v2u o; o.x = pg8::cvt_pk_bf16(bflo(gw.x) * (of[i][0] * rs), bfhi(gw.x) * (of[i][1] * rs)); o.y = pg8::cvt_pk_bf16(bflo(gw.y) * (of[i][2] * rs), bfhi(gw.y) * (of[i][3] * rs));
-        *(GAS v2u*)(yp + 16 * i) = o; }
+        *(GAS v2u*)(YR + pg8::tofs((int)rowq, h * RD + 4 * quad + 16 * i, RW)) = o; }
 }
 __device__ __forceinline__ void ret_phase(Frame& F, const bf16* P, bf16* YR) {
     for (int up = blockIdx.x; up < BATCH * RH * 8; up += F.G) { const int np = up & 7, h = (up >> 3) & 7, b = up >> 6;
@@ -672,7 +699,7 @@
         o.y = pg8::cvt_pk_bf16(w0 * bflo(a.y) + w1 * bflo(bq.y) + w2 * bflo(cq.y), w0 * bfhi(a.y) + w1 * bfhi(bq.y) + w2 * bfhi(cq.y));
         o.z = pg8::cvt_pk_bf16(w0 * bflo(a.z) + w1 * bflo(bq.z) + w2 * bflo(cq.z), w0 * bfhi(a.z) + w1 * bfhi(bq.z) + w2 * bfhi(cq.z));
         o.w = pg8::cvt_pk_bf16(w0 * bflo(a.w) + w1 * bflo(bq.w) + w2 * bflo(cq.w), w0 * bfhi(a.w) + w1 * bfhi(bq.w) + w2 * bfhi(cq.w));
-        *(GAS v4u*)(YB + (size_t)row * AOW + hi * AD + ch * 8) = o; }
+        *(GAS v4u*)(YB + pg8::tofs(row, hi * AD + ch * 8, AOW)) = o; }
 }
 struct Args { Ptrs p; int ph_lo, ph_hi; };
 __global__ void __launch_bounds__(NWAVES * 64, 2) mk_fwd(Args args) {
@@ -694,6 +721,7 @@
 #endif
     const int lo = args.ph_lo, hi = args.ph_hi;
 #define IN(k) (lo <= (k) && (k) < hi)
+#define REPEAT(k) _Pragma("unroll") for (int rep_ = 0; rep_ < ((MK_REPEAT_PHASE == (k)) ? 2 : 1); ++rep_)
 #define SEAM(k) do { if (IN(k) && IN((k) + 1)) GRID_BAR(); } while (0)
     const float* x = args.p.in[0]; float* out = args.p.out;
     bf16* XB = (bf16*)(ws + WS_XB); bf16* HB = (bf16*)(ws + WS_H); bf16* PB = (bf16*)(ws + WS_P); bf16* YR = (bf16*)(ws + WS_YR); bf16* OB = (bf16*)(ws + WS_OB); bf16* YB = (bf16*)(ws + WS_YB);
@@ -701,32 +729,43 @@
     const float* ropec = (const float*)(ws + WS_ROPEC); const float* ropes = (const float*)(ws + WS_ROPES);
     (void)OB; (void)lse;
 
-    if (IN(0)) { p0_prologue(F, args.p); } SEAM(0);
-    if (IN(1)) { pg8::Gemm g{XB, (const bf16*)(ws + WS_WGU1), M, NGU, DM}; pg8::StaticOrder S; S.init(M, NGU, F.G, (int)blockIdx.x);
+    if (IN(0)) REPEAT(0) { p0_prologue(F, args.p); } SEAM(0);
+    if (IN(1)) REPEAT(1) { pg8::Gemm g{XB, (const bf16*)(ws + WS_WGU1), M, NGU, DM}; pg8::StaticOrder S; S.init(M, NGU, F.G, (int)blockIdx.x);
         pg8::EpiSwiGLU E{HB, DFF, rstd};
-        pg8::gemm_phase<pg8::EpiSwiGLU, pg8::StaticOrder, true, true>(F.lds + RING_OFF, g, S, E); } SEAM(1);
-    if (IN(2)) { pg8::Gemm g{HB, (const bf16*)(ws + WS_WD1), M, DM, DFF}; pg8::StaticOrder S; S.init(M, DM, F.G, (int)blockIdx.x);
+        pg8::gemm_phase<pg8::EpiSwiGLU, pg8::StaticOrder, true, true>(F.lds + RING_OFF, g, S, E);
+        if (rep_ == 0) tail_convert<1>(F, args.p, ((M / 256) * (NGU / 256)) % F.G); } SEAM(1);
+    if (IN(2)) REPEAT(2) { pg8::Gemm g{HB, (const bf16*)(ws + WS_WD1), M, DM, DFF}; pg8::StaticOrder S; S.init(M, DM, F.G, (int)blockIdx.x);
         pg8::EpiResid E{x, out, XB, part, DM, 0.5f};
         pg8::gemm_phase<pg8::EpiResid, pg8::StaticOrder, true, true>(F.lds + RING_OFF, g, S, E); } SEAM(2);
-    if (IN(3)) { reduce_rstd(F, part, rstd + M); } SEAM(3);
-    if (IN(4)) { pg8::Gemm g{XB, (const bf16*)(ws + WS_WIN), M, NIN, DM}; pg8::StaticOrder S; S.init(M, NIN, F.G, (int)blockIdx.x);
+#if MK_NULL_PROBE == 2
+    if (IN(2)) { pg8::Gemm g{HB, (const bf16*)(ws + WS_WD1), M, DM, DFF}; pg8::StaticOrder S; S.init(M, DM, F.G, (int)blockIdx.x);
+        pg8::EpiNull E{TB};
+        pg8::gemm_phase<pg8::EpiNull, pg8::StaticOrder, true, true>(F.lds + RING_OFF, g, S, E); GRID_BAR(); }
+#elif MK_NULL_PROBE == 1
+    if (IN(2)) { pg8::Gemm g{XB, (const bf16*)(ws + WS_WGU1), M, NGU, DM}; pg8::StaticOrder S; S.init(M, NGU, F.G, (int)blockIdx.x);
+        pg8::EpiNull E{TB};
+        pg8::gemm_phase<pg8::EpiNull, pg8::StaticOrder, true, true>(F.lds + RING_OFF, g, S, E); GRID_BAR(); }
+#endif
+    if (IN(3)) REPEAT(3) { reduce_rstd(F, part, rstd + M); } SEAM(3);
+    if (IN(4)) REPEAT(4) { pg8::Gemm g{XB, (const bf16*)(ws + WS_WIN), M, NIN, DM}; pg8::StaticOrder S; S.init(M, NIN, F.G, (int)blockIdx.x);
         pg8::EpiInProj E{PB, NIN, rstd + M, ropec, ropes};
-        pg8::gemm_phase<pg8::EpiInProj, pg8::StaticOrder, true, true>(F.lds + RING_OFF, g, S, E); } SEAM(4);
-    if (IN(5)) {
+        pg8::gemm_phase<pg8::EpiInProj, pg8::StaticOrder, true, true>(F.lds + RING_OFF, g, S, E);
+        if (rep_ == 0) tail_convert<2>(F, args.p, ((M / 256) * (NIN / 256)) % F.G); } SEAM(4);
+    if (IN(5)) REPEAT(5) {
 #if MK_NAIVE_MIX
         naive_attn(F, PB, YB);
 #else
         attn_phase(F, PB, OB, lse);
 #endif
     } SEAM(5);
-    if (IN(6)) {
+    if (IN(6)) REPEAT(6) {
 #if MK_NAIVE_MIX
         naive_ret(F, PB, YR);
 #else
         ret_phase(F, PB, YR); attn_merge(F, OB, lse, YB);
 #endif
     } SEAM(6);
-    if (IN(7)) {
+    if (IN(7)) REPEAT(7) {
         { pg8::Gemm g{YB, (const bf16*)(ws + WS_WOB), M, DM, AOW}; pg8::StaticOrder S; S.init(M, DM, F.G, (int)blockIdx.x);
           pg8::EpiGateB E{PB + C_UB, NIN, TB, DM};
           pg8::gemm_phase<pg8::EpiGateB, pg8::StaticOrder, true, true>(F.lds + RING_OFF, g, S, E); }
@@ -734,17 +773,18 @@
           pg8::EpiGateA E{PB + C_UA, NIN, TB, DM, MG, DM};
           pg8::gemm_phase<pg8::EpiGateA, pg8::StaticOrder, true, true>(F.lds + RING_OFF, g, S, E); }
     } SEAM(7);
-    if (IN(8)) { pg8::Gemm g{MG, (const bf16*)(ws + WS_WO), M, DM, DM}; pg8::StaticOrder S; S.init(M, DM, F.G, (int)blockIdx.x);
+    if (IN(8)) REPEAT(8) { pg8::Gemm g{MG, (const bf16*)(ws + WS_WO), M, DM, DM}; pg8::StaticOrder S; S.init(M, DM, F.G, (int)blockIdx.x);
         pg8::EpiResid E{out, out, XB, part, DM, 1.0f};
         pg8::gemm_phase<pg8::EpiResid, pg8::StaticOrder, true, true>(F.lds + RING_OFF, g, S, E); } SEAM(8);
-    if (IN(9)) { reduce_rstd(F, part, rstd + 2 * M); } SEAM(9);
-    if (IN(10)) { pg8::Gemm g{XB, (const bf16*)(ws + WS_WGU2), M, NGU, DM}; pg8::StaticOrder S; S.init(M, NGU, F.G, (int)blockIdx.x);
+    if (IN(9)) REPEAT(9) { reduce_rstd(F, part, rstd + 2 * M); } SEAM(9);
+    if (IN(10)) REPEAT(10) { pg8::Gemm g{XB, (const bf16*)(ws + WS_WGU2), M, NGU, DM}; pg8::StaticOrder S; S.init(M, NGU, F.G, (int)blockIdx.x);
         pg8::EpiSwiGLU E{HB, DFF, rstd + 2 * M};
-        pg8::gemm_phase<pg8::EpiSwiGLU, pg8::StaticOrder, true, true>(F.lds + RING_OFF, g, S, E); } SEAM(10);
-    if (IN(11)) { pg8::Gemm g{HB, (const bf16*)(ws + WS_WD2), M, DM, DFF}; pg8::StaticOrder S; S.init(M, DM, F.G, (int)blockIdx.x);
+        pg8::gemm_phase<pg8::EpiSwiGLU, pg8::StaticOrder, true, true>(F.lds + RING_OFF, g, S, E);
+        if (rep_ == 0) tail_convert<3>(F, args.p, ((M / 256) * (NGU / 256)) % F.G); } SEAM(10);
+    if (IN(11)) REPEAT(11) { pg8::Gemm g{HB, (const bf16*)(ws + WS_WD2), M, DM, DFF}; pg8::StaticOrder S; S.init(M, DM, F.G, (int)blockIdx.x);
         pg8::EpiResid E{out, out, nullptr, part, DM, 0.5f};
         pg8::gemm_phase<pg8::EpiResid, pg8::StaticOrder, true, true>(F.lds + RING_OFF, g, S, E); } SEAM(11);
-    if (IN(12)) { final_norm(F, out, part, args.p.in[14]); }
+    if (IN(12)) REPEAT(12) { final_norm(F, out, part, args.p.in[14]); }
 #undef IN
 #undef SEAM
 }
```

Result: faster. 5.777 ms (-2.2%).
